# Kernel tuning notes

Hardware: AMD Instinct MI355X
Metric: run time of the kernel (lower is better)

Reference implementation:

```python
"""Hybrid interleaved decoder trunk with DEPTH macaron layers that alternate token mixers.

Even layers: sliding-window grouped-query attention (window 128) with learned per-head
attention sinks (gpt-oss style), computed over banded 128-query blocks.
Odd layers: native sparse attention (NSA) with compressed-block, gathered top-k
selected-block and sliding-window branches, merged by learned sigmoid gates.
Every layer: x += 1/2 SwiGLU(norm x); x += mixer(norm x); x += 1/2 SwiGLU(norm x).
All softmax attention uses per-head QK RMS-norm and rotary (theta 5e5) on the first
quarter of each head's dimensions. All mixers are causal.

Inputs: x (BATCH, SEQ, D_MODEL) float32, positions (BATCH, SEQ) int32, and per-layer
parameters stacked along a leading layer axis. Output: (BATCH, SEQ, D_MODEL).
"""
import jax, jax.numpy as jnp
from jax import lax
import numpy as np

D_MODEL = 2048
BATCH = 4
SEQ = 4096
DEPTH = 4

N_MIXERS = 2
D_FF = 5632
SWA_HEAD_DIM = 64
SWA_HEADS = D_MODEL // SWA_HEAD_DIM
SWA_KV_HEADS = SWA_HEADS // 8
SWA_WINDOW = 128
SWA_IN = (SWA_HEADS + 2 * SWA_KV_HEADS) * SWA_HEAD_DIM
NSA_HEAD_DIM = 128
NSA_HEADS = D_MODEL // NSA_HEAD_DIM
NSA_KV_HEADS = 4
CMP_BLOCK = 32
CMP_STRIDE = 16
CMP_HIDDEN = 2 * NSA_HEAD_DIM
SLC_BLOCK = 64
SLC_TOP_N = 16
NSA_WINDOW = 512
NSA_IN = NSA_HEADS * NSA_HEAD_DIM + 6 * NSA_KV_HEADS * NSA_HEAD_DIM + 3 * NSA_HEADS
ATTN_BLOCK = 128
SEL_CHUNK = 32
ROPE_THETA = 500000.0
ROPE_FRACTION = 4
NORM_EPS = 1e-6
NEG_INF = -1e30
FORCE_SCORE = 1e9
TINY = 1e-30
MAX_START_POS = 1024


def rms_norm(x, g):
    xf = x.astype(jnp.float32)
    y = xf * lax.rsqrt(jnp.mean(xf * xf, axis=-1, keepdims=True) + NORM_EPS)
    return (y * g).astype(x.dtype)


def partial_rope(x, pos):
    d = x.shape[-1]
    rd = d // ROPE_FRACTION
    half = rd // 2
    inv = 1.0 / (ROPE_THETA ** (jnp.arange(half, dtype=jnp.float32) * (2.0 / rd)))
    ang = pos.astype(jnp.float32)[..., None] * inv
    ang = ang.reshape(ang.shape[:2] + (1,) * (x.ndim - 3) + (half,))
    cos, sin = jnp.cos(ang), jnp.sin(ang)
    x1, x2, rest = x[..., :half], x[..., half:rd], x[..., rd:]
    rot = jnp.concatenate([x1 * cos - x2 * sin, x2 * cos + x1 * sin], axis=-1).astype(x.dtype)
    return jnp.concatenate([rot, rest], axis=-1)


def swiglu(x, w_in, w_out):
    gate, up = jnp.split(x @ w_in, 2, axis=-1)
    return (jax.nn.silu(gate) * up) @ w_out


def banded_attention(q, k, v, window, sinks=None):
    B, T, G, R, d = q.shape
    nb = T // ATTN_BLOCK
    P = window // ATTN_BLOCK
    qb = q.reshape(B, nb, ATTN_BLOCK, G, R, d)
    pad = ((0, 0), (P, 0), (0, 0), (0, 0), (0, 0))
    kb = jnp.pad(k.reshape(B, nb, ATTN_BLOCK, G, d), pad)
    vb = jnp.pad(v.reshape(B, nb, ATTN_BLOCK, G, d), pad)
    kw = jnp.concatenate([kb[:, s:s + nb] for s in range(P + 1)], axis=2)
    vw = jnp.concatenate([vb[:, s:s + nb] for s in range(P + 1)], axis=2)
    s = jnp.einsum('bnqgrd,bnkgd->bgrnqk', qb, kw).astype(jnp.float32) * (d ** -0.5)
    qi = jnp.arange(ATTN_BLOCK)[:, None]
    ki = jnp.arange((P + 1) * ATTN_BLOCK)[None, :]
    rel = qi + P * ATTN_BLOCK - ki
    kpos = jnp.arange(nb)[:, None, None] * ATTN_BLOCK - P * ATTN_BLOCK + ki
    mask = (rel >= 0) & (rel < window) & (kpos >= 0)
    s = jnp.where(mask, s, NEG_INF)
    if sinks is None:
        p = jax.nn.softmax(s, axis=-1)
    else:
        sink_col = jnp.broadcast_to(sinks.astype(jnp.float32)[:, :, None, None, None], s.shape[:-1] + (1,))
        p = jax.nn.softmax(jnp.concatenate([s, sink_col], axis=-1), axis=-1)[..., :-1]
    o = jnp.einsum('bgrnqk,bnkgd->bnqgrd', p.astype(v.dtype), vw)
    return o.reshape(B, T, G, R, d)


def swa_mixer(x, positions, w_in, q_norm, k_norm, sinks, w_out):
    B, T, _ = x.shape
    G, d = SWA_KV_HEADS, SWA_HEAD_DIM
    R = SWA_HEADS // G
    q, k, v = jnp.split(x @ w_in, [SWA_HEADS * d, (SWA_HEADS + G) * d], axis=-1)
    q = partial_rope(rms_norm(q.reshape(B, T, G, R, d), q_norm), positions)
    k = partial_rope(rms_norm(k.reshape(B, T, G, d), k_norm), positions)
    o = banded_attention(q, k, v.reshape(B, T, G, d), SWA_WINDOW, sinks.reshape(G, R))
    return o.reshape(B, T, SWA_HEADS * d) @ w_out


def compress(t, pe, w1, w2, idx):
    blocks = t[:, idx] + pe[:, None, :]
    hdn = jax.nn.silu(jnp.einsum('bnlgd,ldh->bngh', blocks, w1))
    return jnp.einsum('bngh,hd->bngd', hdn, w2)


def compressed_attention(q, k, v, positions, k_norm, pe_k, w1_k, w2_k, pe_v, w1_v, w2_v):
    B, T, G, R, d = q.shape
    n_cmp = (T - CMP_BLOCK) // CMP_STRIDE + 1
    starts = jnp.arange(n_cmp) * CMP_STRIDE
    idx = starts[:, None] + jnp.arange(CMP_BLOCK)[None, :]
    end_idx = starts + CMP_BLOCK - 1
    k_c = partial_rope(rms_norm(compress(k, pe_k, w1_k, w2_k, idx), k_norm), positions[:, end_idx])
    v_c = compress(v, pe_v, w1_v, w2_v, idx)
    s = jnp.einsum('btgrd,bngd->bgrtn', q, k_c).astype(jnp.float32) * (d ** -0.5)
    mask = end_idx[None, :] <= jnp.arange(T)[:, None]
    s = jnp.where(mask, s, NEG_INF)
    e = jnp.exp(s - jnp.max(s, axis=-1, keepdims=True)) * mask
    p = e / jnp.maximum(jnp.sum(e, axis=-1, keepdims=True), TINY)
    o = jnp.einsum('bgrtn,bngd->btgrd', p.astype(v.dtype), v_c)
    return o, p


def select_blocks(p_cmp, T):
    n_cmp = p_cmp.shape[-1]
    n_slc = T // SLC_BLOCK
    cs = jnp.arange(n_cmp)[:, None] * CMP_STRIDE
    ss = jnp.arange(n_slc)[None, :] * SLC_BLOCK
    overlap = ((cs < ss + SLC_BLOCK) & (cs + CMP_BLOCK > ss)).astype(jnp.float32)
    imp = jnp.einsum('bgrtn,nj->bgtj', p_cmp, overlap)
    t = jnp.arange(T)[:, None]
    j = jnp.arange(n_slc)[None, :]
    cur = t // SLC_BLOCK
    forced = (j == 0) | (j == cur) | (j == cur - 1)
    imp = jnp.where(forced, FORCE_SCORE, jnp.where(j * SLC_BLOCK <= t, imp, NEG_INF))
    _, idx = lax.top_k(imp, min(SLC_TOP_N, n_slc))
    return idx.transpose(0, 2, 1, 3)


def selected_attention(q, k, v, blk_idx):
    B, T, G, R, d = q.shape
    n_slc = T // SLC_BLOCK
    n_top = blk_idx.shape[-1]
    kb = k.reshape(B, n_slc, SLC_BLOCK, G, d).transpose(0, 3, 1, 2, 4)
    vb = v.reshape(B, n_slc, SLC_BLOCK, G, d).transpose(0, 3, 1, 2, 4)
    nc = T // SEL_CHUNK
    qc = q.reshape(B, nc, SEL_CHUNK, G, R, d).transpose(1, 0, 2, 3, 4, 5)
    ic = blk_idx.reshape(B, nc, SEL_CHUNK, G, n_top).transpose(1, 0, 2, 3, 4)
    tc = jnp.arange(T).reshape(nc, SEL_CHUNK)
    b_ix = jnp.arange(B)[:, None, None, None]
    g_ix = jnp.arange(G)[None, None, :, None]

    def chunk(args):
        q_, i_, t_ = args
        k_sel = kb[b_ix, g_ix, i_]
        v_sel = vb[b_ix, g_ix, i_]
        s = jnp.einsum('bcgrd,bcgnld->bcgrnl', q_, k_sel).astype(jnp.float32) * (d ** -0.5)
        kpos = i_[..., None] * SLC_BLOCK + jnp.arange(SLC_BLOCK)
        mask = (kpos <= t_[None, :, None, None, None])[:, :, :, None]
        s = jnp.where(mask, s, NEG_INF)
        p = jax.nn.softmax(s.reshape(s.shape[:4] + (n_top * SLC_BLOCK,)), axis=-1).reshape(s.shape)
        return jnp.einsum('bcgrnl,bcgnld->bcgrd', p.astype(v.dtype), v_sel)

    o = lax.map(chunk, (qc, ic, tc))
    return o.transpose(1, 0, 2, 3, 4, 5).reshape(B, T, G, R, d)


def nsa_mixer(x, positions, w_in, q_norm, k_norm, pe_k, w1_k, w2_k, pe_v, w1_v, w2_v, w_out):
    B, T, _ = x.shape
    H, G, d = NSA_HEADS, NSA_KV_HEADS, NSA_HEAD_DIM
    R = H // G
    splits = np.cumsum([H * d] + [G * d] * 6).tolist()
    q, kc, vc, ks, vs, kw, vw, gates = jnp.split(x @ w_in, splits, axis=-1)
    q = partial_rope(rms_norm(q.reshape(B, T, G, R, d), q_norm), positions)
    kc, vc, ks, vs, kw, vw = [t.reshape(B, T, G, d) for t in (kc, vc, ks, vs, kw, vw)]
    o_cmp, p_cmp = compressed_attention(q, kc, vc, positions, k_norm, pe_k, w1_k, w2_k, pe_v, w1_v, w2_v)
    ks = partial_rope(rms_norm(ks, k_norm), positions)
    o_slc = selected_attention(q, ks, vs, select_blocks(p_cmp, T))
    kw = partial_rope(rms_norm(kw, k_norm), positions)
    o_win = banded_attention(q, kw, vw, NSA_WINDOW)
    g = jax.nn.sigmoid(gates.reshape(B, T, 3, G, R))[..., None]
    o = g[:, :, 0] * o_cmp + g[:, :, 1] * o_slc + g[:, :, 2] * o_win
    return o.reshape(B, T, H * d) @ w_out


def setup_inputs(seed: int = 0) -> dict:
    key = jax.random.key(seed)
    k = jax.random.split(key, 24)
    n_swa = len(range(0, DEPTH, N_MIXERS))
    n_nsa = len(range(1, DEPTH, N_MIXERS))

    def dense(kk, shape, fan_in):
        return jax.random.normal(kk, shape, jnp.float32) * (fan_in ** -0.5)

    def gain(kk, shape):
        return 1.0 + 0.02 * jax.random.normal(kk, shape, jnp.float32)

    hd = NSA_HEAD_DIM
    x = jax.random.normal(k[0], (BATCH, SEQ, D_MODEL), jnp.float32)
    positions = (jax.random.randint(k[1], (BATCH, 1), 0, MAX_START_POS, dtype=jnp.int32)
                 + jnp.arange(SEQ, dtype=jnp.int32)[None, :])
    return {
        'x': x,
        'positions': positions,
        'ffn1_norm': gain(k[2], (DEPTH, D_MODEL)),
        'ffn1_w_in': dense(k[3], (DEPTH, D_MODEL, 2 * D_FF), D_MODEL),
        'ffn1_w_out': dense(k[4], (DEPTH, D_FF, D_MODEL), D_FF),
        'mix_norm': gain(k[5], (DEPTH, D_MODEL)),
        'ffn2_norm': gain(k[6], (DEPTH, D_MODEL)),
        'ffn2_w_in': dense(k[7], (DEPTH, D_MODEL, 2 * D_FF), D_MODEL),
        'ffn2_w_out': dense(k[8], (DEPTH, D_FF, D_MODEL), D_FF),
        'swa_w_in': dense(k[9], (n_swa, D_MODEL, SWA_IN), D_MODEL),
        'swa_q_norm': gain(k[10], (n_swa, SWA_HEAD_DIM)),
        'swa_k_norm': gain(k[11], (n_swa, SWA_HEAD_DIM)),
        'swa_sinks': jax.random.normal(k[12], (n_swa, SWA_HEADS), jnp.float32),
        'swa_w_out': dense(k[13], (n_swa, SWA_HEADS * SWA_HEAD_DIM, D_MODEL), SWA_HEADS * SWA_HEAD_DIM),
        'nsa_w_in': dense(k[14], (n_nsa, D_MODEL, NSA_IN), D_MODEL),
        'nsa_q_norm': gain(k[15], (n_nsa, hd)),
        'nsa_k_norm': gain(k[16], (n_nsa, hd)),
        'nsa_cmp_pe_k': 0.1 * jax.random.normal(k[17], (n_nsa, CMP_BLOCK, hd), jnp.float32),
        'nsa_cmp_w1_k': dense(k[18], (n_nsa, CMP_BLOCK, hd, CMP_HIDDEN), CMP_BLOCK * hd),
        'nsa_cmp_w2_k': dense(k[19], (n_nsa, CMP_HIDDEN, hd), CMP_HIDDEN),
        'nsa_cmp_pe_v': 0.1 * jax.random.normal(k[20], (n_nsa, CMP_BLOCK, hd), jnp.float32),
        'nsa_cmp_w1_v': dense(k[21], (n_nsa, CMP_BLOCK, hd, CMP_HIDDEN), CMP_BLOCK * hd),
        'nsa_cmp_w2_v': dense(k[22], (n_nsa, CMP_HIDDEN, hd), CMP_HIDDEN),
        'nsa_w_out': dense(k[23], (n_nsa, NSA_HEADS * hd, D_MODEL), NSA_HEADS * hd),
    }


def reference(x, positions, ffn1_norm, ffn1_w_in, ffn1_w_out, mix_norm, ffn2_norm, ffn2_w_in, ffn2_w_out,
              swa_w_in, swa_q_norm, swa_k_norm, swa_sinks, swa_w_out,
              nsa_w_in, nsa_q_norm, nsa_k_norm, nsa_cmp_pe_k, nsa_cmp_w1_k, nsa_cmp_w2_k,
              nsa_cmp_pe_v, nsa_cmp_w1_v, nsa_cmp_w2_v, nsa_w_out):
    h = x
    for i in range(DEPTH):
        h = h + 0.5 * swiglu(rms_norm(h, ffn1_norm[i]), ffn1_w_in[i], ffn1_w_out[i])
        hn = rms_norm(h, mix_norm[i])
        j = i // N_MIXERS
        if i % N_MIXERS == 0:
            h = h + swa_mixer(hn, positions, swa_w_in[j], swa_q_norm[j], swa_k_norm[j], swa_sinks[j], swa_w_out[j])
        else:
            h = h + nsa_mixer(hn, positions, nsa_w_in[j], nsa_q_norm[j], nsa_k_norm[j],
                              nsa_cmp_pe_k[j], nsa_cmp_w1_k[j], nsa_cmp_w2_k[j],
                              nsa_cmp_pe_v[j], nsa_cmp_w1_v[j], nsa_cmp_w2_v[j], nsa_w_out[j])
        h = h + 0.5 * swiglu(rms_norm(h, ffn2_norm[i]), ffn2_w_in[i], ffn2_w_out[i])
    return h
```

## Files before the change

### kernel.hip

```cpp
#include <hip/hip_runtime.h>
#include <cstdio>
#include <cstdint>

#define DI __device__ __forceinline__
#define GAS __attribute__((address_space(1)))
#define LAS __attribute__((address_space(3)))

#ifndef RES_LO
#define RES_LO 0
#endif
#ifndef NSTAGES
#define NSTAGES 12
#endif

typedef unsigned short bf16_t;
typedef short bf16x8 __attribute__((ext_vector_type(8)));
typedef short s16x4 __attribute__((ext_vector_type(4)));
typedef float f32x4 __attribute__((ext_vector_type(4)));
typedef float f32x2 __attribute__((ext_vector_type(2)));
typedef float f32x16 __attribute__((ext_vector_type(16)));
typedef unsigned u32x4 __attribute__((ext_vector_type(4)));
typedef unsigned u32x2 __attribute__((ext_vector_type(2)));

constexpr int NB = 4, T = 4096, DM = 2048, M = NB * T, DFF = 5632, NFF = 2 * DFF, DEPTH = 4;
constexpr int SW_N = 2560;
constexpr int NS_NREAL = 5168, NS_N = 5120;
constexpr int NS_KC = 2048, NS_VC = 2560, NS_KS = 3072, NS_VS = 3584, NS_KW = 4096, NS_VW = 4608;
constexpr float EPS = 1e-6f;

constexpr size_t MiB = 1u << 20;
constexpr size_t al(size_t x) { return (x + MiB - 1) / MiB * MiB; }
constexpr size_t WS_CTL = 0, CTL_ZERO_BYTES = 32768;
constexpr size_t SZ_WFI = (size_t)NFF * DM * 2, SZ_WFO = (size_t)DM * DFF * 2, SZ_WSI = (size_t)SW_N * DM * 2, SZ_WO = (size_t)DM * DM * 2, SZ_WNI = (size_t)NS_N * DM * 2;
constexpr size_t SZ_W1 = (size_t)256 * 4096 * 2, SZ_W2 = (size_t)128 * 256 * 2, SZ_BIASP = (size_t)32 * 256 * 4;
constexpr size_t WS_WFI = 1 * MiB;
constexpr size_t WS_WFO = al(WS_WFI + 8 * SZ_WFI);
constexpr size_t WS_WSI = al(WS_WFO + 8 * SZ_WFO);
constexpr size_t WS_WSO = al(WS_WSI + 2 * SZ_WSI);
constexpr size_t WS_WNI = al(WS_WSO + 2 * SZ_WO);
constexpr size_t WS_WNO = al(WS_WNI + 2 * SZ_WNI);
constexpr size_t WS_W1 = al(WS_WNO + 2 * SZ_WO);
constexpr size_t WS_W2 = al(WS_W1 + 4 * SZ_W1);
constexpr size_t WS_BIASP = WS_W2 + 4 * SZ_W2;
constexpr size_t WS_ROPE64 = al(WS_BIASP + 4 * SZ_BIASP);
constexpr size_t WS_ROPE128 = al(WS_ROPE64 + (size_t)M * 16 * 4);
constexpr size_t WS_HB = al(WS_ROPE128 + (size_t)M * 32 * 4);
constexpr size_t WS_LB = al(WS_HB + (size_t)M * DM * 2);
constexpr size_t WS_ROWSS = al(WS_LB + (size_t)M * DM * 2);
constexpr size_t WS_ACT = al(WS_ROWSS + (size_t)M * 32 * 4);
constexpr size_t WS_OB = al(WS_ACT + (size_t)M * DFF * 2);
constexpr size_t WS_KC = al(WS_OB + (size_t)M * DM * 2);
constexpr size_t WS_VC = WS_KC + 1 * MiB;
constexpr size_t WS_WG = WS_VC + 1 * MiB;
constexpr size_t SZ_WG = (size_t)64 * DM * 2;
constexpr size_t WS_GATES = WS_WG + 1 * MiB;
constexpr size_t WS_END = WS_GATES + 4 * MiB;
static_assert((size_t)M * NS_N * 2 <= (size_t)M * DFF * 2, "nsa projections fit the activation region");

constexpr int CW_BAR = 4096;

constexpr int MISC_OFF = 154624;
constexpr int LDS_BYTES = 155648;
constexpr int NWAVES = 8;

DI unsigned cvtpk(float lo, float hi) { unsigned r; asm volatile("v_cvt_pk_bf16_f32 %0, %1, %2" : "=v"(r) : "v"(lo), "v"(hi)); return r; }
DI float bf2f(unsigned short b) { return __builtin_bit_cast(float, (unsigned)b << 16); }
DI float bflo(unsigned w) { return __builtin_bit_cast(float, w << 16); }
DI float bfhi(unsigned w) { return __builtin_bit_cast(float, w & 0xffff0000u); }
DI unsigned short f2bf1(float f) { return (unsigned short)(cvtpk(f, 0.f) & 0xffffu); }
DI float fast_rcp(float x) { return __builtin_amdgcn_rcpf(x); }
DI float fast_exp2(float x) { return __builtin_amdgcn_exp2f(x); }
DI float silu(float x) { return x * fast_rcp(1.f + fast_exp2(-1.4426950408889634f * x)); }
DI float sigmoidf_(float x) { return fast_rcp(1.f + fast_exp2(-1.4426950408889634f * x)); }
DI float sum_xor16(float s) { auto r = __builtin_amdgcn_permlane16_swap(__float_as_uint(s), __float_as_uint(s), false, false); return __uint_as_float(r[0]) + __uint_as_float(r[1]); }
DI float sum_xor32(float s) { auto r = __builtin_amdgcn_permlane32_swap(__float_as_uint(s), __float_as_uint(s), false, false); return __uint_as_float(r[0]) + __uint_as_float(r[1]); }
DI int lane_id_v() { int l; asm volatile("v_mbcnt_lo_u32_b32 %0, -1, 0\n\tv_mbcnt_hi_u32_b32 %0, -1, %0" : "=v"(l)); return l; }
#define LDS_WAIT() asm volatile("s_waitcnt lgkmcnt(0)" ::: "memory")
#define VM_WAIT() asm volatile("s_waitcnt vmcnt(0)" ::: "memory")

namespace pg8 {
constexpr int BM = 256, BK = 64, HALF = 128, HTB = HALF * BK * 2, STAGE_BYTES = 8 * HTB, NXCD = 8, WGM = 8;
__host__ __device__ __forceinline__ int lds_byte(int r, int c) { const int st = (r >> 4) * 2 + (c >> 5), rr = r & 15, cc = c & 31, ob = rr * 64 + cc * 2; return st * 1024 + (ob ^ (((ob >> 9) & 1) << 5)); }
__host__ __device__ __forceinline__ void stage_rc(int b, int& R, int& C) { const int st = b / 1024, sb = b % 1024, swz = sb ^ (((sb >> 9) & 1) << 5); R = (st >> 1) * 16 + swz / 64; C = (st & 1) * 32 + (swz % 64) / 2; }
__host__ __device__ __forceinline__ int perm32(int rho) { const int n = rho >> 4, i = rho & 15; return 8 * (i >> 2) + 4 * n + (i & 3); }
struct Unit { int pm, pn; };
struct Gemm { const bf16_t* A; const bf16_t* Bt; int M, N, K; };
struct StaticOrder {
    int nM, nN, nwg, G, c;
    __host__ __device__ void init(int M_, int N_, int G_, int c_) { nM = M_ / BM; nN = N_ / BM; nwg = nM * nN; G = G_; c = c_; }
    __host__ __device__ bool next(int i, Unit& u) const {
        const long L = (long)i * G + c; if (L >= nwg) return false;
        int wgid = (int)L; { const int q = nwg / NXCD, r = nwg % NXCD, xcd = wgid % NXCD, off = wgid / NXCD; wgid = (xcd < r ? xcd * (q + 1) : r * (q + 1) + (xcd - r) * q) + off; }
        const int nig = WGM * nN, gid = wgid / nig, fm = gid * WGM, gsz = (nM - fm) < WGM ? (nM - fm) : WGM;
        u.pm = fm + ((wgid % nig) % gsz); u.pn = (wgid % nig) / gsz; return true;
    }
    __device__ __forceinline__ void a_ready(const Unit&) const {}
    __device__ __forceinline__ void done(const Unit&) const {}
};

DI void load_rs(const float* rowss, int row0, int fq, float (&rs)[2][4]) {
    float a[2][4][8];
#pragma unroll
    for (int ai = 0; ai < 2; ++ai)
#pragma unroll
        for (int m = 0; m < 4; ++m)
#pragma unroll
            for (int q = 0; q < 8; ++q) a[ai][m][q] = ((const GAS float*)rowss)[(size_t)(fq * 8 + q) * M + row0 + ai * HALF + m * 16];
    asm volatile("" ::: "memory");
    float eps = EPS; asm volatile("" : "+v"(eps));
#pragma unroll
    for (int ai = 0; ai < 2; ++ai)
#pragma unroll
        for (int m = 0; m < 4; ++m) {
            float s = ((a[ai][m][0] + a[ai][m][1]) + (a[ai][m][2] + a[ai][m][3])) + ((a[ai][m][4] + a[ai][m][5]) + (a[ai][m][6] + a[ai][m][7]));
            s = sum_xor32(sum_xor16(s));
            rs[ai][m] = __builtin_amdgcn_rsqf(s * (1.0f / DM) + eps);
        }
}
constexpr int RSC_OFF = 131072, RSC_WAVE_BYTES = 1024;
DI void cached_rs(const float* rowss, int pm, int row0, int wid, int fr, int fq, float (&rs)[2][4]) {
    LAS float* slot = (LAS float*)(unsigned)(RSC_OFF + wid * RSC_WAVE_BYTES);
    const int tag = ((volatile LAS int*)slot)[0];
    if (__builtin_amdgcn_readfirstlane(tag) != pm) {
        load_rs(rowss, row0, fq, rs);
        if (fq == 0) {
#pragma unroll
            for (int ai = 0; ai < 2; ++ai)
#pragma unroll
                for (int m = 0; m < 4; ++m) slot[16 + 16 * (4 * ai + m) + fr] = rs[ai][m];
        }
        if (fq == 0 && fr == 0) ((volatile LAS int*)slot)[0] = pm;
    } else {
#pragma unroll
        for (int ai = 0; ai < 2; ++ai)
#pragma unroll
            for (int m = 0; m < 4; ++m) rs[ai][m] = slot[16 + 16 * (4 * ai + m) + fr];
    }
}
DI void cached_rs_reset(int wid) {
    if (lane_id_v() == 0) ((volatile LAS int*)(unsigned)(RSC_OFF + wid * RSC_WAVE_BYTES))[0] = -1;
}
struct EpiSwiGLU {
    static constexpr bool PERM = true, AFTER_DRAIN = false, WIDE = false;
    bf16_t* O; const float* rowss;
    DI void operator()(const f32x4 (&acc)[2][2][4][2], const Unit& u, int wr, int wc, int fr, int fq) const {
        const int row0 = u.pm * BM + wr * 64 + fr, col0 = u.pn * HALF + wc * 32 + 8 * fq;
        float rs[2][4]; cached_rs(rowss, u.pm, row0, wr * 4 + wc, fr, fq, rs);
#pragma unroll
        for (int ai = 0; ai < 2; ++ai)
#pragma unroll
            for (int m = 0; m < 4; ++m) {
                const float r = rs[ai][m], rn = -1.4426950408889634f * r, r2 = r * r;
                u32x4 w;
#pragma unroll
                for (int n = 0; n < 2; ++n)
#pragma unroll
                    for (int h2 = 0; h2 < 2; ++h2) {
                        const f32x2 g = {acc[ai][0][m][n][2 * h2], acc[ai][0][m][n][2 * h2 + 1]}, uu = {acc[ai][1][m][n][2 * h2], acc[ai][1][m][n][2 * h2 + 1]};
                        f32x2 t = g * rn; t = __builtin_elementwise_min(t, (f32x2){60.f, 60.f});
                        f32x2 d; d.x = fast_exp2(t.x); d.y = fast_exp2(t.y); d = d + 1.0f;
                        const float R = fast_rcp(d.x * d.y);
                        const f32x2 q = (f32x2){d.y, d.x} * R;
                        const f32x2 o = ((g * uu) * r2) * q;
                        const unsigned pk = cvtpk(o.x, o.y);
                        if (n == 0) { if (h2 == 0) w.x = pk; else w.y = pk; } else { if (h2 == 0) w.z = pk; else w.w = pk; }
                    }
                *(GAS u32x4*)(O + (size_t)(row0 + ai * HALF + m * 16) * DFF + col0) = w;
            }
    }
};
struct EpiScaleBf16 {
    static constexpr bool PERM = true, AFTER_DRAIN = false, WIDE = false;
    bf16_t* O; int ldc; const float* rowss;
    DI void operator()(const f32x4 (&acc)[2][2][4][2], const Unit& u, int wr, int wc, int fr, int fq) const {
        const int row0 = u.pm * BM + wr * 64 + fr, col0 = u.pn * BM + wc * 32 + 8 * fq;
        float rs[2][4]; cached_rs(rowss, u.pm, row0, wr * 4 + wc, fr, fq, rs);
#pragma unroll
        for (int ai = 0; ai < 2; ++ai)
#pragma unroll
            for (int m = 0; m < 4; ++m) {
                const float r = rs[ai][m]; bf16_t* rowp = O + (size_t)(row0 + ai * HALF + m * 16) * ldc + col0;
#pragma unroll
                for (int bj = 0; bj < 2; ++bj) { const f32x4 v0 = acc[ai][bj][m][0] * r, v1 = acc[ai][bj][m][1] * r;
                    u32x4 w; w.x = cvtpk(v0[0], v0[1]); w.y = cvtpk(v0[2], v0[3]); w.z = cvtpk(v1[0], v1[1]); w.w = cvtpk(v1[2], v1[3]);
                    *(GAS u32x4*)(rowp + bj * HALF) = w; }
            }
    }
};
struct EpiResid {
    static constexpr bool PERM = true, AFTER_DRAIN = false, WIDE = true;
    bf16_t* hi; bf16_t* lo; float* out; float* rowss; float scale;
    DI void operator()(const f32x4 (&acc)[2][2][4][2], const Unit& u, int wr, int wc, int fr, int fq) const {
        const int row0 = u.pm * BM + wr * 64 + fr, col0 = u.pn * BM + wc * 64 + 8 * fq;
        const size_t hbase = (size_t)u.pn * ((size_t)M * 256) + wc * 64 + 8 * fq;
        u32x4 H[2][4][2];
#pragma unroll
        for (int ai = 0; ai < 2; ++ai)
#pragma unroll
            for (int m = 0; m < 4; ++m)
#pragma unroll
                for (int bj = 0; bj < 2; ++bj) H[ai][m][bj] = *(const GAS u32x4*)(hi + hbase + (size_t)(row0 + ai * HALF + m * 16) * 256 + bj * 32);
        asm volatile("" ::: "memory");
#pragma unroll
        for (int ai = 0; ai < 2; ++ai) {
#pragma unroll
            for (int m = 0; m < 4; ++m) {
                const int r = row0 + ai * HALF + m * 16; const size_t off = (size_t)r * DM + col0; float ss = 0.f;
#pragma unroll
                for (int bj = 0; bj < 2; ++bj) {
                    const u32x4 h = H[ai][m][bj];
                    const f32x4 a0 = acc[ai][bj][m][0], a1 = acc[ai][bj][m][1];
                    float v[8];
                    v[0] = bflo(h.x) + a0[0] * scale; v[1] = bfhi(h.x) + a0[1] * scale;
                    v[2] = bflo(h.y) + a0[2] * scale; v[3] = bfhi(h.y) + a0[3] * scale;
                    v[4] = bflo(h.z) + a1[0] * scale; v[5] = bfhi(h.z) + a1[1] * scale;
                    v[6] = bflo(h.w) + a1[2] * scale; v[7] = bfhi(h.w) + a1[3] * scale;
#pragma unroll
                    for (int e = 0; e < 8; ++e) ss += v[e] * v[e];
                    u32x4 nh;
                    nh.x = cvtpk(v[0], v[1]); nh.y = cvtpk(v[2], v[3]); nh.z = cvtpk(v[4], v[5]); nh.w = cvtpk(v[6], v[7]);
                    *(GAS u32x4*)(hi + hbase + (size_t)r * 256 + bj * 32) = nh;
                    if (out) { *(GAS f32x4*)(out + off + bj * 32) = (f32x4){v[0], v[1], v[2], v[3]}; *(GAS f32x4*)(out + off + bj * 32 + 4) = (f32x4){v[4], v[5], v[6], v[7]}; }
                }
                ss = sum_xor32(sum_xor16(ss));
                if (fq == 0) ((GAS float*)rowss)[(size_t)(u.pn * 4 + wc) * M + r] = ss;
            }
        }
    }
};

template <class Epi, class Sched, int KC, bool ALIGN_EPI = false, bool SP2 = false, bool ATILED = false>
__device__ __forceinline__ void gemm_phase(LAS unsigned char* lds, const Gemm g, const Sched& S, const Epi& E, int wave_s) {
    int tid_ = wave_s * 64 + lane_id_v(); asm volatile("" : "+v"(tid_));
    const int tid = tid_, wid = __builtin_amdgcn_readfirstlane(tid >> 6), lane = tid & 63, wr = wid >> 2, wc = wid & 3, fr = lane & 15, fq = lane >> 4;
    constexpr int K = KC, nt = K / BK;
    unsigned voffA[2], voffB[2];
#pragma unroll
    for (int i = 0; i < 2; ++i) { int R, C; stage_rc(tid * 16 + i * 8192, R, C);
        const int Rb = Epi::WIDE ? (64 * (R >> 5) + perm32(R & 31)) : (Epi::PERM ? ((R & ~31) + perm32(R & 31)) : R);
        voffA[i] = ATILED ? (unsigned)(R * 256 + C) * 2u : (unsigned)(R * K + C) * 2u; voffB[i] = (unsigned)(Rb * K + C) * 2u; }
    const size_t kstep = (size_t)(BK * 2);
    const size_t hstep = (size_t)HALF * K * 2;
    const size_t hstepB = Epi::WIDE ? (size_t)32 * K * 2 : hstep;
    const size_t tstep = 2 * hstep;
    const size_t hstepA = ATILED ? (size_t)HALF * 512 : hstep, tstepA = 2 * hstepA;
    const size_t panelA = (size_t)g.M * 512;
#define PG8_AOFF(t_) (ATILED ? (size_t)((t_) >> 2) * panelA + (size_t)((t_) & 3) * kstep : (size_t)(t_) * kstep)
    const unsigned ldsw = (unsigned)wid * 1024u;
    const int aoff = lds_byte(wr * 64 + fr, fq * 8), boff = lds_byte(wc * 32 + fr, fq * 8);
#define PG8_SA(b, h) (((b) * 2 + (h)) * HTB)
#define PG8_SB(b, h) ((4 + (b) * 2 + (h)) * HTB)
#define PG8_STAGE(bufoff, gbase, voff) do { _Pragma("unroll") for (int _i = 0; _i < 2; ++_i) \
        __builtin_amdgcn_global_load_lds((const unsigned*)((const char*)(gbase) + (voff)[_i]), (LAS unsigned*)(lds + (bufoff) + ldsw + _i * 8192), 16, 0, 0); } while (0)
#define PG8_LDA(dst, b, h) do { _Pragma("unroll") for (int m = 0; m < 4; ++m) _Pragma("unroll") for (int k = 0; k < 2; ++k) dst[m][k] = *(const LAS bf16x8*)(lds + PG8_SA(b, h) + aoff + m * 2048 + k * 1024); } while (0)
#define PG8_LDB(dst, b, h) do { _Pragma("unroll") for (int n = 0; n < 2; ++n) _Pragma("unroll") for (int k = 0; k < 2; ++k) dst[n][k] = *(const LAS bf16x8*)(lds + PG8_SB(b, h) + boff + n * 2048 + k * 1024); } while (0)
#define PG8_MMA(ai, bj, At, Bt) do { __builtin_amdgcn_s_setprio(1); _Pragma("unroll") for (int m = 0; m < 4; ++m) _Pragma("unroll") for (int n = 0; n < 2; ++n) _Pragma("unroll") for (int k = 0; k < 2; ++k) \
        acc[ai][bj][m][n] = __builtin_amdgcn_mfma_f32_16x16x32_bf16(Bt[n][k], At[m][k], acc[ai][bj][m][n], 0, 0, 0); __builtin_amdgcn_s_setprio(0); } while (0)
#define PG8_WAIT_V(n) asm volatile("s_waitcnt vmcnt(" #n ")" ::: "memory")
#define PG8_WAIT_L(n) asm volatile("s_waitcnt lgkmcnt(" #n ")" ::: "memory")
#define PG8_BAR __builtin_amdgcn_s_barrier()
#define PG8_SCHED __builtin_amdgcn_sched_barrier(0)
    Unit cur, nxt; int ui = 0;
    if (!S.next(0, cur)) return;
    f32x4 acc[2][2][4][2];
#pragma unroll
    for (int a = 0; a < 2; ++a)
#pragma unroll
        for (int b = 0; b < 2; ++b)
#pragma unroll
            for (int m = 0; m < 4; ++m)
#pragma unroll
                for (int n = 0; n < 2; ++n) acc[a][b][m][n] = (f32x4){0.f, 0.f, 0.f, 0.f};
    bf16x8 At[4][2], B0[2][2], B1[2][2];
    const char* cA = (const char*)g.A + (size_t)cur.pm * tstepA; const char* cB = (const char*)g.Bt + (size_t)cur.pn * tstep;
    S.a_ready(cur);
    if constexpr (SP2) {
        PG8_STAGE(PG8_SB(0, 0), cB, voffB); PG8_STAGE(PG8_SB(0, 1), cB + hstepB, voffB); PG8_STAGE(PG8_SA(0, 0), cA, voffA); PG8_STAGE(PG8_SA(0, 1), cA + hstepA, voffA);
        if (wr == 1) PG8_BAR;
        PG8_WAIT_V(2); PG8_BAR;
        PG8_STAGE(PG8_SB(1, 0), cB + kstep, voffB); PG8_STAGE(PG8_SA(1, 0), cA + kstep, voffA); PG8_STAGE(PG8_SB(1, 1), cB + hstepB + kstep, voffB);
        PG8_WAIT_V(6); PG8_BAR;
    } else {
        PG8_STAGE(PG8_SB(0, 0), cB, voffB); PG8_STAGE(PG8_SA(0, 0), cA, voffA); PG8_STAGE(PG8_SB(0, 1), cB + hstepB, voffB); PG8_STAGE(PG8_SA(0, 1), cA + hstepA, voffA);
        if (wr == 1) PG8_BAR;
        PG8_WAIT_V(4); PG8_BAR;
        PG8_STAGE(PG8_SB(1, 0), cB + kstep, voffB); PG8_STAGE(PG8_SA(1, 0), cA + kstep, voffA); PG8_STAGE(PG8_SB(1, 1), cB + hstepB + kstep, voffB);
        PG8_WAIT_V(6); PG8_BAR;
    }
    for (;;) {
        const bool has_next = S.next(ui + 1, nxt);
        const char* nA = has_next ? (const char*)g.A + (size_t)nxt.pm * tstepA : cA; const char* nB = has_next ? (const char*)g.Bt + (size_t)nxt.pn * tstep : cB;
        for (int t = 0; t < nt; t += 2) {
            const bool last = (t == nt - 2);
            const char* a1 = cA + PG8_AOFF(t + 1);
            const char* a2 = last ? nA : cA + PG8_AOFF(t + 2); const char* b2 = last ? nB : cB + (size_t)(t + 2) * kstep;
            const char* a3 = a2 + kstep; const char* b3 = b2 + kstep;
            if (last && has_next) S.a_ready(nxt);
            if constexpr (SP2) {
            PG8_LDB(B0, 0, 0); PG8_LDB(B1, 0, 1); PG8_SCHED; PG8_LDA(At, 0, 0); PG8_STAGE(PG8_SA(1, 1), a1 + hstepA, voffA);
            PG8_WAIT_V(8); PG8_WAIT_L(0); PG8_BAR; PG8_MMA(0, 0, At, B0); PG8_MMA(0, 1, At, B1); PG8_BAR; PG8_SCHED;
            PG8_LDA(At, 0, 1); PG8_STAGE(PG8_SB(0, 0), b2, voffB); PG8_STAGE(PG8_SB(0, 1), b2 + hstepB, voffB); PG8_STAGE(PG8_SA(0, 0), a2, voffA);
            PG8_WAIT_V(8); PG8_WAIT_L(0); PG8_BAR; PG8_MMA(1, 0, At, B0); PG8_MMA(1, 1, At, B1); PG8_BAR; PG8_SCHED;
            PG8_LDB(B0, 1, 0); PG8_LDB(B1, 1, 1); PG8_SCHED; PG8_LDA(At, 1, 0); PG8_STAGE(PG8_SA(0, 1), a2 + hstepA, voffA);
            PG8_WAIT_V(8); PG8_WAIT_L(0); PG8_BAR; PG8_MMA(0, 0, At, B0); PG8_MMA(0, 1, At, B1); PG8_BAR; PG8_SCHED;
            PG8_LDA(At, 1, 1); PG8_STAGE(PG8_SB(1, 0), b3, voffB); PG8_STAGE(PG8_SB(1, 1), b3 + hstepB, voffB); PG8_STAGE(PG8_SA(1, 0), a3, voffA);
            PG8_WAIT_V(8); PG8_WAIT_L(0); PG8_BAR; PG8_MMA(1, 0, At, B0); PG8_MMA(1, 1, At, B1); PG8_BAR; PG8_SCHED;
            } else {
            PG8_LDB(B0, 0, 0); PG8_SCHED; PG8_LDA(At, 0, 0); PG8_STAGE(PG8_SA(1, 1), a1 + hstepA, voffA);
            PG8_WAIT_L(8); PG8_BAR; PG8_WAIT_L(0); PG8_MMA(0, 0, At, B0); PG8_BAR; PG8_SCHED;
            PG8_LDB(B1, 0, 1); PG8_STAGE(PG8_SB(0, 0), b2, voffB);
            PG8_BAR; PG8_WAIT_L(0); PG8_MMA(0, 1, At, B1); PG8_BAR;
            PG8_LDA(At, 0, 1); PG8_STAGE(PG8_SA(0, 0), a2, voffA);
            PG8_BAR; PG8_WAIT_L(0); PG8_MMA(1, 0, At, B0); PG8_BAR; PG8_SCHED;
            PG8_STAGE(PG8_SB(0, 1), b2 + hstepB, voffB);
            PG8_WAIT_V(6); PG8_BAR; PG8_MMA(1, 1, At, B1); PG8_BAR;
            PG8_LDB(B0, 1, 0); PG8_SCHED; PG8_LDA(At, 1, 0); PG8_STAGE(PG8_SA(0, 1), a2 + hstepA, voffA);
            PG8_WAIT_L(8); PG8_BAR; PG8_WAIT_L(0); PG8_MMA(0, 0, At, B0); PG8_BAR; PG8_SCHED;
            PG8_LDB(B1, 1, 1); PG8_STAGE(PG8_SB(1, 0), b3, voffB);
            PG8_BAR; PG8_WAIT_L(0); PG8_MMA(0, 1, At, B1); PG8_BAR;
            PG8_LDA(At, 1, 1); PG8_STAGE(PG8_SA(1, 0), a3, voffA);
            PG8_BAR; PG8_WAIT_L(0); PG8_MMA(1, 0, At, B0); PG8_BAR; PG8_SCHED;
            PG8_STAGE(PG8_SB(1, 1), b3 + hstepB, voffB);
            PG8_WAIT_V(6); PG8_BAR; PG8_MMA(1, 1, At, B1); PG8_BAR;
            }
        }
        if constexpr (ALIGN_EPI) { if (wr == 0) PG8_BAR; }
        if constexpr (!Epi::AFTER_DRAIN) { E(acc, cur, wr, wc, fr, fq); S.done(cur); }
        if (!has_next) break;
#pragma unroll
        for (int a = 0; a < 2; ++a)
#pragma unroll
            for (int b = 0; b < 2; ++b)
#pragma unroll
                for (int m = 0; m < 4; ++m)
#pragma unroll
                    for (int n = 0; n < 2; ++n) acc[a][b][m][n] = (f32x4){0.f, 0.f, 0.f, 0.f};
        cur = nxt; cA = nA; cB = nB; ++ui;
        if constexpr (ALIGN_EPI) { if (wr == 1) PG8_BAR; }
    }
    PG8_WAIT_V(0);
    if constexpr (!ALIGN_EPI) { if (wr == 0) PG8_BAR; }
    PG8_BAR;
#undef PG8_AOFF
#undef PG8_SA
#undef PG8_SB
#undef PG8_STAGE
#undef PG8_LDA
#undef PG8_LDB
#undef PG8_MMA
#undef PG8_WAIT_V
#undef PG8_WAIT_L
#undef PG8_BAR
#undef PG8_SCHED
}
}

#define XB_TMO      128
#define XB_XCNT(j)  (256  + 64 * (j))
#define XB_XSUB(j)  (1280 + 64 * (j))
#define XB_XGEN(j)  (2304 + 64 * (j))
#define XB_TOP      3328
#define XB_TOPGEN   3392
#define XCD_BAR_WORDS 3456
#define XB_SPIN_CAP (1u << 18)
__device__ __forceinline__ unsigned xb_ld(unsigned* p)              { return __hip_atomic_load(p, __ATOMIC_RELAXED, __HIP_MEMORY_SCOPE_AGENT); }
__device__ __forceinline__ unsigned xb_add(unsigned* p, unsigned v) { return __hip_atomic_fetch_add(p, v, __ATOMIC_RELAXED, __HIP_MEMORY_SCOPE_AGENT); }
__device__ __forceinline__ unsigned xb_xcc_id() { return (unsigned)__builtin_amdgcn_s_getreg((3 << 11) | 20) & 0xFu; }
#define XB_SPIN(cond, bar) do { unsigned _sp = 0; while (cond) { __builtin_amdgcn_s_sleep(1); \
    if ((++_sp & 255u) == 0u) { if (xb_ld(&(bar)[XB_TMO])) break; if (_sp > XB_SPIN_CAP) { atomicAdd(&(bar)[XB_TMO], 1u); break; } } } } while (0)
struct XcdBarrier { unsigned* bar; unsigned x; volatile LAS unsigned* st; };
__device__ __forceinline__ XcdBarrier xcd_barrier_post(unsigned* bar, volatile LAS unsigned* st) {
    XcdBarrier b; b.bar = bar; b.x = xb_xcc_id(); b.st = st;
    if (threadIdx.x == 0) (void)xb_add(&bar[XB_XCNT(b.x)], 1u);
    return b;
}
__device__ __forceinline__ void xcd_barrier_complete(unsigned* bar, unsigned x, unsigned& nloc, unsigned& nx) {
    const unsigned G = gridDim.x * gridDim.y * gridDim.z;
    unsigned sum, cnt, mine, sp = 0u;
    for (;;) {
        sum = 0u; cnt = 0u; mine = 0u;
#pragma unroll
        for (unsigned j = 0; j < 16; ++j) { const unsigned c = xb_ld(&bar[XB_XCNT(j)]); sum += c; cnt += (c > 0u) ? 1u : 0u; mine = (j == x) ? c : mine; }
        if (sum == G) break;
        __builtin_amdgcn_s_sleep(1);
        if ((++sp & 255u) == 0u) { if (xb_ld(&bar[XB_TMO])) break; if (sp > XB_SPIN_CAP) { atomicAdd(&bar[XB_TMO], 1u); break; } }
    }
    nloc = mine > 0u ? mine : 1u; nx = cnt > 0u ? cnt : 1u;
}
__device__ __forceinline__ void xcd_barrier(const XcdBarrier& b, bool thread0) {
    asm volatile("s_waitcnt vmcnt(0)" ::: "memory");
    __syncthreads();
    if (thread0) {
        unsigned* bar = b.bar;
        __builtin_amdgcn_s_waitcnt(0);
        unsigned nloc = b.st[0], nx = b.st[1];
        if (nloc == 0u) { xcd_barrier_complete(bar, b.x, nloc, nx); b.st[0] = nloc; b.st[1] = nx; }
        const unsigned old = xb_add(&bar[XB_XSUB(b.x)], 1u);
        const unsigned gen = old / nloc;
        if (old + 1u == (gen + 1u) * nloc) {
            __builtin_amdgcn_fence(__ATOMIC_RELEASE, "agent");
            asm volatile("s_waitcnt vmcnt(0)" ::: "memory");
            const unsigned og = xb_add(&bar[XB_TOP], 1u);
            const unsigned tg = og / nx;
            if (og + 1u == (tg + 1u) * nx) xb_add(&bar[XB_TOPGEN], 1u);
            else XB_SPIN(xb_ld(&bar[XB_TOPGEN]) == tg, bar);
            __builtin_amdgcn_fence(__ATOMIC_ACQUIRE, "agent");
            xb_add(&bar[XB_XGEN(b.x)], 1u);
            asm volatile("s_waitcnt vmcnt(0)" ::: "memory");
        } else {
            XB_SPIN(xb_ld(&bar[XB_XGEN(b.x)]) == gen, bar);
            __builtin_amdgcn_fence(__ATOMIC_ACQUIRE, "agent");
            asm volatile("s_waitcnt vmcnt(0)" ::: "memory");
        }
    }
    __syncthreads();
}

__device__ __forceinline__ void xcd_barrier_local(const XcdBarrier& b, bool thread0) {
    asm volatile("s_waitcnt vmcnt(0)" ::: "memory");
    __syncthreads();
    if (thread0) {
        unsigned* bar = b.bar;
        __builtin_amdgcn_s_waitcnt(0);
        const unsigned nloc = b.st[0];
        const unsigned old = xb_add(&bar[XB_XSUB(b.x)], 1u);
        const unsigned gen = old / nloc;
        if (old + 1u == (gen + 1u) * nloc) xb_add(&bar[XB_XGEN(b.x)], 1u);
        else XB_SPIN(xb_ld(&bar[XB_XGEN(b.x)]) == gen, bar);
        __builtin_amdgcn_fence(__ATOMIC_ACQUIRE, "agent");
        asm volatile("s_waitcnt vmcnt(0)" ::: "memory");
    }
    __syncthreads();
}

namespace att {
#define SBAR() __builtin_amdgcn_sched_barrier(0)
constexpr float NEGS = -1e30f;
constexpr float M_INIT = -30000.f;
DI int crow(int r, int hi) { return (r & 3) + 8 * (r >> 2) + 4 * hi; }
template <int D> DI int koff(int row, int cb) { return row * (2 * D) + (cb ^ ((row & 7) << 4)); }
template <int D> DI int v_st(int k, int c) { const int kk = (k & ~0xC) | ((k & 4) << 1) | ((k & 8) >> 1); return ((kk >> 3) * (D / 32) + (c >> 5)) * 512 + ((kk & 7) * 32 + (c & 31)) * 2; }
DI int v_rd_base(int lane) { return ((lane & 3) << 3) | (((lane >> 2) & 3) << 6) | (((lane >> 4) & 1) << 5) | (((lane >> 5) & 1) << 8); }
template <int D> constexpr int v_rd_off(int d0, int ks, int half) { return d0 * 512 + ks * (2 * (D / 32) * 512) + half * ((D / 32) * 512); }
template <int OFF> DI s16x4 tr_read(int vb) { s16x4 r; asm volatile("ds_read_b64_tr_b16 %0, %1 offset:%2" : "=&v"(r) : "v"(vb), "i"(OFF) : "memory"); return r; }

template <int D> struct Core {
    float m_reg, l_reg; f32x16 o[D / 32]; bf16x8 qr[D / 16];
};
template <int D> DI void core_reset(Core<D>& c, float m0, float l0) {
    c.m_reg = m0; c.l_reg = l0;
#pragma unroll
    for (int d = 0; d < D / 32; ++d)
#pragma unroll
        for (int r = 0; r < 16; ++r) c.o[d][r] = 0.f;
}
template <int D> DI void load_q(Core<D>& c, const bf16_t* qrow, int hi) {
#pragma unroll
    for (int d0 = 0; d0 < D / 16; ++d0) c.qr[d0] = *(const GAS bf16x8*)(qrow + d0 * 16 + hi * 8);
}
template <int D, int NBT = 4> DI void qkt(f32x16& p0, f32x16& p1, const char* Ks, const bf16x8* qr, int r32, int hi) {
#pragma unroll
    for (int r = 0; r < 16; ++r) { p0[r] = 0.f; p1[r] = 0.f; }
    int rowb = r32 * (2 * D), swz = (r32 & 7) << 4; asm volatile("" : "+v"(rowb), "+v"(swz));
#pragma unroll
    for (int g4 = 0; g4 < D / (16 * NBT); ++g4) {
        bf16x8 kf[2 * NBT];
#pragma unroll
        for (int i = 0; i < NBT; ++i) { const int cb = ((g4 * NBT + i) * 16 + hi * 8) * 2;
            const char* kp = Ks + rowb + (cb ^ swz);
            kf[2 * i] = *reinterpret_cast<const bf16x8*>(kp);
            kf[2 * i + 1] = *reinterpret_cast<const bf16x8*>(kp + 64 * D); }
        SBAR();
#pragma unroll
        for (int i = 0; i < NBT; ++i) {
            p0 = __builtin_amdgcn_mfma_f32_32x32x16_bf16(kf[2 * i], qr[g4 * NBT + i], p0, 0, 0, 0);
            p1 = __builtin_amdgcn_mfma_f32_32x32x16_bf16(kf[2 * i + 1], qr[g4 * NBT + i], p1, 0, 0, 0); }
        SBAR();
    }
}
template <int D> DI void softmax_tile(f32x16& p0, f32x16& p1, float& m_reg, float& l_reg, float& alpha, bf16x8& pa0, bf16x8& pa1, bf16x8& pa2, bf16x8& pa3, bool rowok) {
    constexpr float SCALE = (D == 64) ? 0.125f : 0.088388347648318440f;
    constexpr float C = SCALE * 1.4426950408889634f, THRR = 8.f / SCALE;
    float pmax = p0[0];
#pragma unroll
    for (int r = 1; r < 16; ++r) pmax = fmaxf(pmax, p0[r]);
#pragma unroll
    for (int r = 0; r < 16; ++r) pmax = fmaxf(pmax, p1[r]);
    { auto rr = __builtin_amdgcn_permlane32_swap(__float_as_uint(pmax), __float_as_uint(pmax), false, false);
      pmax = fmaxf(__uint_as_float(rr[0]), __uint_as_float(rr[1])); }
    if (!rowok) pmax = NEGS;
    float mn;
    if (__builtin_expect(__all(pmax - m_reg <= THRR), 1)) { mn = m_reg; alpha = 1.f; }
    else { mn = fmaxf(m_reg, pmax); alpha = fast_exp2((m_reg - mn) * C); m_reg = mn; }
    const float mnC = rowok ? -mn * C : -__builtin_inff();
#pragma unroll
    for (int r = 0; r < 16; ++r) { p0[r] = fast_exp2(fmaf(p0[r], C, mnC)); p1[r] = fast_exp2(fmaf(p1[r], C, mnC)); }
    float ps = 0.f;
#pragma unroll
    for (int r = 0; r < 16; ++r) ps += p0[r];
#pragma unroll
    for (int r = 0; r < 16; ++r) ps += p1[r];
    { auto rr = __builtin_amdgcn_permlane32_swap(__float_as_uint(ps), __float_as_uint(ps), false, false);
      ps = __uint_as_float(rr[0]) + __uint_as_float(rr[1]); }
    l_reg = l_reg * alpha + ps;
#define PK4(P, BASE, OUT) do { unsigned a0 = cvtpk(P[BASE + 0], P[BASE + 1]), a1 = cvtpk(P[BASE + 2], P[BASE + 3]);   \
    unsigned b0 = cvtpk(P[BASE + 4], P[BASE + 5]), b1 = cvtpk(P[BASE + 6], P[BASE + 7]);                              \
    auto r0 = __builtin_amdgcn_permlane32_swap(a0, b0, false, false); auto r1 = __builtin_amdgcn_permlane32_swap(a1, b1, false, false); \
    u32x4 w = {r0[0], r1[0], r0[1], r1[1]}; OUT = *reinterpret_cast<bf16x8*>(&w); } while (0)
    PK4(p0, 0, pa0); PK4(p0, 8, pa1); PK4(p1, 0, pa2); PK4(p1, 8, pa3);
#undef PK4
}
template <int D, int D0> DI void pv_one(f32x16& od, int vb, bf16x8 pa0, bf16x8 pa1, bf16x8 pa2, bf16x8 pa3) {
    const s16x4 l0 = tr_read<v_rd_off<D>(D0, 0, 0)>(vb), h0 = tr_read<v_rd_off<D>(D0, 0, 1)>(vb), l1 = tr_read<v_rd_off<D>(D0, 1, 0)>(vb), h1 = tr_read<v_rd_off<D>(D0, 1, 1)>(vb);
    const s16x4 l2 = tr_read<v_rd_off<D>(D0, 2, 0)>(vb), h2 = tr_read<v_rd_off<D>(D0, 2, 1)>(vb), l3 = tr_read<v_rd_off<D>(D0, 3, 0)>(vb), h3 = tr_read<v_rd_off<D>(D0, 3, 1)>(vb);
    asm volatile("s_waitcnt lgkmcnt(0)" ::: "memory"); SBAR();
#define PK(L, H) (bf16x8){L[0], L[1], L[2], L[3], H[0], H[1], H[2], H[3]}
    od = __builtin_amdgcn_mfma_f32_32x32x16_bf16(pa0, PK(l0, h0), od, 0, 0, 0);
    od = __builtin_amdgcn_mfma_f32_32x32x16_bf16(pa1, PK(l1, h1), od, 0, 0, 0);
    od = __builtin_amdgcn_mfma_f32_32x32x16_bf16(pa2, PK(l2, h2), od, 0, 0, 0);
    od = __builtin_amdgcn_mfma_f32_32x32x16_bf16(pa3, PK(l3, h3), od, 0, 0, 0);
#undef PK
}
template <int D> DI void pv_all(f32x16* o, int vb, bf16x8 pa0, bf16x8 pa1, bf16x8 pa2, bf16x8 pa3) {
    pv_one<D, 0>(o[0], vb, pa0, pa1, pa2, pa3); pv_one<D, 1>(o[1], vb, pa0, pa1, pa2, pa3);
    if constexpr (D == 128) { pv_one<D, 2>(o[2], vb, pa0, pa1, pa2, pa3); pv_one<D, 3>(o[3], vb, pa0, pa1, pa2, pa3); }
}
template <int D> struct StgH { bf16x8 x[D / 64]; };
template <int D> DI void stg_ld(StgH<D>& s, const bf16_t* g, int pitch, int tid) {
    if constexpr (D == 128) { const int sr = tid >> 4, sc = (tid & 15) * 8;
        s.x[0] = *(const GAS bf16x8*)(g + (size_t)sr * pitch + sc); s.x[1] = *(const GAS bf16x8*)(g + (size_t)(sr + 32) * pitch + sc);
    } else { const int sr = tid >> 3, sc = (tid & 7) * 8; s.x[0] = *(const GAS bf16x8*)(g + (size_t)sr * pitch + sc); }
}
template <int D> DI void stg_wrK(const StgH<D>& s, char* Kl, int tid) {
    if constexpr (D == 128) { const int sr = tid >> 4, sc = (tid & 15) * 8; *(bf16x8*)(Kl + koff<D>(sr, sc * 2)) = s.x[0]; *(bf16x8*)(Kl + koff<D>(sr + 32, sc * 2)) = s.x[1]; }
    else { const int sr = tid >> 3, sc = (tid & 7) * 8; *(bf16x8*)(Kl + koff<D>(sr, sc * 2)) = s.x[0]; }
}
template <int D> DI void stg_wrV(const StgH<D>& s, char* Vl, int tid) {
    if constexpr (D == 128) { const int sr = tid >> 4, sc = (tid & 15) * 8; *(bf16x8*)(Vl + v_st<D>(sr, sc)) = s.x[0]; *(bf16x8*)(Vl + v_st<D>(sr + 32, sc)) = s.x[1]; }
    else { const int sr = tid >> 3, sc = (tid & 7) * 8; *(bf16x8*)(Vl + v_st<D>(sr, sc)) = s.x[0]; }
}
#define LBAR() asm volatile("s_waitcnt lgkmcnt(0)\n\ts_barrier" ::: "memory")
template <int D, class MaskF>
DI void tile_finish(Core<D>& c, f32x16& p0, f32x16& p1, int j, const MaskF& mk, float* ws, int vb, int r32, int hi) {
    if (mk.partial(j)) { const int kb = 64 * j;
#pragma unroll
        for (int r = 0; r < 16; ++r) { const int k0 = kb + crow(r, hi); if (!mk.ok(j, k0)) p0[r] = NEGS; if (!mk.ok(j, k0 + 32)) p1[r] = NEGS; } }
    float alpha; bf16x8 pa0, pa1, pa2, pa3;
    softmax_tile<D>(p0, p1, c.m_reg, c.l_reg, alpha, pa0, pa1, pa2, pa3, mk.rowok(j));
    if (__any(alpha < 1.f)) { if (hi == 0) ws[32 + r32] = alpha; LDS_WAIT();
#pragma unroll
        for (int r = 0; r < 16; ++r) { const float a = ws[32 + crow(r, hi)];
#pragma unroll
            for (int d = 0; d < D / 32; ++d) c.o[d][r] *= a; } }
    SBAR();
    pv_all<D>(c.o, vb, pa0, pa1, pa2, pa3);
}
template <int D, bool PIPE, class Seq, class MaskF, class KX>
DI void run_tiles(Core<D>& c, char* kv, float* ws, const bf16_t* Kg0, const bf16_t* Vg0, int pitch, const Seq& seq, const MaskF& mk, const KX& kx, int tid_, int lane_) {
    constexpr int KB = 64 * D * 2;
    int tid = tid_, lane = lane_; asm volatile("" : "+v"(tid), "+v"(lane));
    const int r32 = lane & 31, hi = lane >> 5;
    int t0; if (!seq.first(t0)) return;
    const int vb0 = (int)(uintptr_t)(kv + 2 * KB) + v_rd_base(lane);
    StgH<D> sk, sv;
    if constexpr (!PIPE) {
        stg_ld<D>(sk, Kg0 + (size_t)64 * t0 * pitch, pitch, tid); stg_ld<D>(sv, Vg0 + (size_t)64 * t0 * pitch, pitch, tid);
        LBAR();
        kx.apply(sk, t0, tid); stg_wrK<D>(sk, kv, tid); stg_wrV<D>(sv, kv + 2 * KB, tid);
        LBAR();
        int buf = 0;
        for (;;) {
            int t1 = 0; const bool e1 = seq.next(t0, t1);
            if (e1) { stg_ld<D>(sk, Kg0 + (size_t)64 * t1 * pitch, pitch, tid); stg_ld<D>(sv, Vg0 + (size_t)64 * t1 * pitch, pitch, tid); }
            f32x16 p0, p1; qkt<D>(p0, p1, kv + buf * KB, c.qr, r32, hi);
            tile_finish<D>(c, p0, p1, t0, mk, ws, vb0 + buf * KB, r32, hi);
            if (e1) { kx.apply(sk, t1, tid); stg_wrK<D>(sk, kv + (buf ^ 1) * KB, tid); stg_wrV<D>(sv, kv + 2 * KB + (buf ^ 1) * KB, tid); }
            LBAR();
            if (!e1) break;
            t0 = t1; buf ^= 1;
        }
    } else {
    int t1 = 0, t2 = 0, t3 = 0;
    bool e1 = seq.next(t0, t1), e2 = e1 && seq.next(t1, t2), e3 = e2 && seq.next(t2, t3);
    stg_ld<D>(sk, Kg0 + (size_t)64 * t0 * pitch, pitch, tid); stg_ld<D>(sv, Vg0 + (size_t)64 * t0 * pitch, pitch, tid);
    LBAR();
    kx.apply(sk, t0, tid); stg_wrK<D>(sk, kv, tid); stg_wrV<D>(sv, kv + 2 * KB, tid);
    if (e1) { stg_ld<D>(sk, Kg0 + (size_t)64 * t1 * pitch, pitch, tid); kx.apply(sk, t1, tid); stg_wrK<D>(sk, kv + KB, tid); }
    LBAR();
    f32x16 pA0, pA1, pB0, pB1;
    qkt<D>(pA0, pA1, kv, c.qr, r32, hi);
    if (e2) stg_ld<D>(sk, Kg0 + (size_t)64 * t2 * pitch, pitch, tid);
    if (e1) stg_ld<D>(sv, Vg0 + (size_t)64 * t1 * pitch, pitch, tid);
    LBAR();
#define ATT_STEP(P0, P1, Q0, Q1, PAR) do { \
        if (e2) { kx.apply(sk, t2, tid); stg_wrK<D>(sk, kv + (PAR) * KB, tid); } \
        if (e1) stg_wrV<D>(sv, kv + 2 * KB + ((PAR) ^ 1) * KB, tid); \
        if (e3) stg_ld<D>(sk, Kg0 + (size_t)64 * t3 * pitch, pitch, tid); \
        if (e2) stg_ld<D>(sv, Vg0 + (size_t)64 * t2 * pitch, pitch, tid); \
        if (e1) qkt<D>(Q0, Q1, kv + ((PAR) ^ 1) * KB, c.qr, r32, hi); \
        tile_finish<D>(c, P0, P1, t0, mk, ws, vb0 + (PAR) * KB, r32, hi); \
        LBAR(); \
    } while (0)
    for (;;) {
        ATT_STEP(pA0, pA1, pB0, pB1, 0);
        if (!e1) break;
        t0 = t1; t1 = t2; t2 = t3; e1 = e2; e2 = e3; e3 = e2 && seq.next(t2, t3);
        ATT_STEP(pB0, pB1, pA0, pA1, 1);
        if (!e1) break;
        t0 = t1; t1 = t2; t2 = t3; e1 = e2; e2 = e3; e3 = e2 && seq.next(t2, t3);
    }
#undef ATT_STEP
    }
}
#undef SBAR
}

struct Args { const float* in[24]; float* out; unsigned char* ws; };
template <int OFF> DI unsigned long long karg_u64() {
    unsigned long long v; auto kp = __builtin_amdgcn_kernarg_segment_ptr();
    asm volatile("s_load_dwordx2 %0, %1, %2\n\ts_waitcnt lgkmcnt(0)" : "=s"(v) : "s"(kp), "n"(OFF));
    return v;
}
template <int I> DI const float* arg_in() { return (const float*)karg_u64<8 * I>(); }
DI float* arg_out() { return (float*)karg_u64<192>(); }
DI unsigned char* arg_ws() { return (unsigned char*)karg_u64<200>(); }

DI float wave_sum(float v) {
#pragma unroll
    for (int o = 1; o < 64; o <<= 1) v += __shfl_xor(v, o);
    return v;
}
struct TJob { const float* src; const float* gain; bf16_t* dst; int K, pitch, nsrc, ndst, mode, coff; };
DI void get_job(int j, TJob& J) {
    unsigned char* ws = arg_ws(); J.gain = nullptr; J.mode = 0; J.coff = 0;
    if (j < 16) { const int L = j >> 2, k = j & 3, w = k >> 1;
        if ((k & 1) == 0) { J.src = (w ? arg_in<7>() : arg_in<3>()) + (size_t)L * DM * NFF; J.gain = (w ? arg_in<6>() : arg_in<2>()) + (size_t)L * DM; J.dst = (bf16_t*)(ws + WS_WFI + (size_t)(L * 2 + w) * SZ_WFI);
            J.K = DM; J.pitch = NFF; J.nsrc = NFF; J.ndst = NFF; J.mode = 1; }
        else { J.src = (w ? arg_in<8>() : arg_in<4>()) + (size_t)L * DFF * DM; J.dst = (bf16_t*)(ws + WS_WFO + (size_t)(L * 2 + w) * SZ_WFO); J.K = DFF; J.pitch = DM; J.nsrc = DM; J.ndst = DM; }
    } else if (j < 24) { const int jj = j - 16, L2 = jj >> 2, k = jj & 3;
        if (k == 0) { J.src = arg_in<9>() + (size_t)L2 * DM * SW_N; J.gain = arg_in<5>() + (size_t)(2 * L2) * DM; J.dst = (bf16_t*)(ws + WS_WSI + (size_t)L2 * SZ_WSI); J.K = DM; J.pitch = SW_N; J.nsrc = SW_N; J.ndst = SW_N; }
        else if (k == 1) { J.src = arg_in<13>() + (size_t)L2 * DM * DM; J.dst = (bf16_t*)(ws + WS_WSO + (size_t)L2 * SZ_WO); J.K = DM; J.pitch = DM; J.nsrc = DM; J.ndst = DM; }
        else if (k == 2) { J.src = arg_in<14>() + (size_t)L2 * DM * NS_NREAL; J.gain = arg_in<5>() + (size_t)(2 * L2 + 1) * DM; J.dst = (bf16_t*)(ws + WS_WNI + (size_t)L2 * SZ_WNI); J.K = DM; J.pitch = NS_NREAL; J.nsrc = NS_N; J.ndst = NS_N; }
        else { J.src = arg_in<23>() + (size_t)L2 * DM * DM; J.dst = (bf16_t*)(ws + WS_WNO + (size_t)L2 * SZ_WO); J.K = DM; J.pitch = DM; J.nsrc = DM; J.ndst = DM; }
    } else if (j >= 32) { const int L2 = j - 32;
        J.src = arg_in<14>() + (size_t)L2 * DM * NS_NREAL; J.gain = arg_in<5>() + (size_t)(2 * L2 + 1) * DM; J.dst = (bf16_t*)(ws + WS_WG + (size_t)L2 * SZ_WG); J.K = DM; J.pitch = NS_NREAL; J.nsrc = 48; J.ndst = 64; J.coff = NS_N;
    } else { const int jj = j - 24, L2 = jj >> 2, k = jj & 3;
        if (k < 2) { J.src = (k == 0 ? arg_in<18>() : arg_in<21>()) + (size_t)L2 * 4096 * 256; J.dst = (bf16_t*)(ws + WS_W1 + (size_t)(L2 * 2 + k) * SZ_W1); J.K = 4096; J.pitch = 256; J.nsrc = 256; J.ndst = 256; J.mode = 2; }
        else { J.src = (k == 2 ? arg_in<19>() : arg_in<22>()) + (size_t)L2 * 256 * 128; J.dst = (bf16_t*)(ws + WS_W2 + (size_t)(L2 * 2 + (k - 2)) * SZ_W2); J.K = 256; J.pitch = 128; J.nsrc = 128; J.ndst = 128; }
    }
}
DI void transpose_item(const TJob& J, LAS float* scr, int item, int lane) {
    const int nblk = J.ndst / 64, kb = item / nblk, nb = item % nblk, k0 = 64 * kb, n0 = 64 * nb;
    int sc0 = n0; if (J.mode == 1) sc0 = ((n0 & 255) >> 7) * DFF + (n0 >> 8) * 128 + (n0 & 127);
    const int ln = lane & 15, kr = lane >> 4;
    const int col = J.coff + sc0 + 4 * ln; const bool okc = (n0 + 4 * ln) < J.nsrc;
    f32x4 v[16];
#pragma unroll
    for (int i = 0; i < 16; ++i) v[i] = okc ? __builtin_nontemporal_load((const GAS f32x4*)(J.src + (size_t)(k0 + 4 * i + kr) * J.pitch + col)) : (f32x4){0.f, 0.f, 0.f, 0.f};
#pragma unroll
    for (int i = 0; i < 16; ++i) { LAS float* d = scr + (4 * i + kr) * 65 + 4 * ln; d[0] = v[i][0]; d[1] = v[i][1]; d[2] = v[i][2]; d[3] = v[i][3]; }
    const int c = lane & 7;
    f32x4 ga = {1.f, 1.f, 1.f, 1.f}, gb = {1.f, 1.f, 1.f, 1.f};
    if (J.gain) { ga = *(const GAS f32x4*)(J.gain + k0 + 8 * c); gb = *(const GAS f32x4*)(J.gain + k0 + 8 * c + 4); }
    LDS_WAIT(); asm volatile("" ::: "memory");
#pragma unroll
    for (int jx = 0; jx < 8; ++jx) { const int n = (lane >> 3) + 8 * jx; const LAS float* s = scr + (8 * c) * 65 + n;
        u32x4 o; o.x = cvtpk(s[0 * 65] * ga[0], s[1 * 65] * ga[1]); o.y = cvtpk(s[2 * 65] * ga[2], s[3 * 65] * ga[3]); o.z = cvtpk(s[4 * 65] * gb[0], s[5 * 65] * gb[1]); o.w = cvtpk(s[6 * 65] * gb[2], s[7 * 65] * gb[3]);
        const int nn = n0 + n, k8 = (k0 >> 3) + c;
        const size_t di = J.mode == 2 ? ((size_t)((nn >> 5) * (J.K >> 4) + (k8 >> 1)) * 64 + (nn & 31) + 32 * (k8 & 1)) * 8
                                       : (size_t)nn * J.K + k0 + 8 * c;
        *(GAS u32x4*)(J.dst + di) = o; }
    LDS_WAIT(); asm volatile("" ::: "memory");
}
constexpr int NJOBS_PRO = 30;
__device__ const unsigned char JOB_ORDER[NJOBS_PRO] = {12,13,14,15,22,23,28,29,30,31,33,8,9,10,20,4,5,6,7,18,19,24,25,26,27,32,16,2,1,0};
DI void prologue(LAS unsigned char* lds, int vcu, int G, int wave, int lane) {
    unsigned char* const wsb = arg_ws();
    LAS float* scr = (LAS float*)(lds + wave * 16640);
    const int gw = vcu * NWAVES + wave, NGW = G * NWAVES;
    {
        const int* pos = (const int*)arg_in<1>();
        float* t64 = (float*)(wsb + WS_ROPE64); float* t128 = (float*)(wsb + WS_ROPE128);
        const int i = lane < 8 ? lane : lane - 8;
        const double ex = lane < 8 ? (double)i / 8.0 : (double)i / 16.0;
        const float inv = (float)(1.0 / exp2(ex * 18.931568569324174));
        for (int m = gw; m < M; m += NGW) {
            if (lane < 24) {
                const float ang = (float)((const GAS int*)pos)[m] * inv;
                double rev = (double)ang * 0.15915494309189535; rev -= floor(rev);
                const float fr = (float)rev;
                const float sn = __builtin_amdgcn_sinf(fr), cs = __builtin_amdgcn_cosf(fr);
                if (lane < 8) { ((GAS float*)t64)[(size_t)m * 16 + i] = cs; ((GAS float*)t64)[(size_t)m * 16 + 8 + i] = sn; }
                else { ((GAS float*)t128)[(size_t)m * 32 + i] = cs; ((GAS float*)t128)[(size_t)m * 32 + 16 + i] = sn; }
            }
        }
    }
    {
        const float* x = arg_in<0>(); bf16_t* hb = (bf16_t*)(wsb + WS_HB); bf16_t* lb = (bf16_t*)(wsb + WS_LB); float* rowss = (float*)(wsb + WS_ROWSS);
        for (int m = gw; m < M; m += NGW) {
            const GAS f32x4* xr = (const GAS f32x4*)(x + (size_t)m * DM) + lane; float s = 0.f;
            GAS u32x2* l8 = (GAS u32x2*)(lb + (size_t)m * DM) + lane;
#pragma unroll
            for (int jx = 0; jx < 8; ++jx) { const f32x4 v = xr[64 * jx]; s += (v[0] * v[0] + v[1] * v[1]) + (v[2] * v[2] + v[3] * v[3]);
                u32x2 w; w.x = cvtpk(v[0], v[1]); w.y = cvtpk(v[2], v[3]);
                { const int c = (jx * 64 + lane) * 4; *(GAS u32x2*)(hb + (size_t)(c >> 8) * ((size_t)M * 256) + (size_t)m * 256 + (c & 255)) = w; }
                if (RES_LO) { u32x2 wl; wl.x = cvtpk(v[0] - bflo(w.x), v[1] - bfhi(w.x)); wl.y = cvtpk(v[2] - bflo(w.y), v[3] - bfhi(w.y)); l8[64 * jx] = wl; } }
            s = wave_sum(s);
            if (lane < 32) ((GAS float*)rowss)[(size_t)lane * M + m] = lane == 0 ? s : 0.f;
        }
    }
    {
        for (int tk = gw; tk < 128; tk += NGW) { const int L2 = tk >> 6, kvi = (tk >> 5) & 1, l = tk & 31;
            const float* pe = (kvi ? arg_in<20>() : arg_in<17>()) + (size_t)L2 * 32 * 128 + l * 128;
            const float* w1 = (kvi ? arg_in<21>() : arg_in<18>()) + (size_t)L2 * 4096 * 256 + (size_t)l * 128 * 256;
            f32x4 acc = {0.f, 0.f, 0.f, 0.f};
            for (int d = 0; d < 128; ++d) { const float p = ((const GAS float*)pe)[d]; const f32x4 w = ((const GAS f32x4*)(w1 + (size_t)d * 256))[lane]; acc += w * p; }
            ((GAS f32x4*)(wsb + WS_BIASP + (size_t)(L2 * 2 + kvi) * SZ_BIASP + (size_t)l * 256 * 4))[lane] = acc;
        }
    }
    int off = gw;
    for (int jo = 0; jo < NJOBS_PRO; ++jo) {
        const int j = (int)JOB_ORDER[jo];
        TJob J; get_job(j, J);
        const int nitems = (J.K / 64) * (J.ndst / 64);
        int it = off;
        for (; it < nitems; it += NGW) transpose_item(J, scr, it, lane);
        off = it - nitems;
    }
}

DI void convert_deferred(LAS unsigned char* lds, int L2, int idx, int NIDLE, int wave, int lane) {
    LAS float* scr = (LAS float*)(lds + wave * 16640);
    const int gw = idx * NWAVES + wave, NGW = NIDLE * NWAVES;
    int off = gw;
#pragma unroll 1
    for (int q = 0; q < 2; ++q) {
        const int j = q == 0 ? 17 + 4 * L2 : 3 + 8 * L2;
        TJob J; get_job(j, J);
        const int nitems = (J.K / 64) * (J.ndst / 64);
        int it = off;
        for (; it < nitems; it += NGW) transpose_item(J, scr, it, lane);
        off = it - nitems;
    }
}

template <int CTRL> DI float dppf(float v) { return __builtin_bit_cast(float, __builtin_amdgcn_update_dpp(0, __builtin_bit_cast(int, v), CTRL, 0xF, 0xF, false)); }
template <int LPR> DI float row_sum(float ss) {
    ss += dppf<0xB1>(ss); ss += dppf<0x4E>(ss); ss += dppf<0x141>(ss);
    if constexpr (LPR == 16) ss += dppf<0x140>(ss);
    return ss;
}
template <int HD> DI void norm_rope8(float (&x)[8], const float* gain, const float* tab  , int sub) {
    constexpr int LPR = HD / 8, HALFR = HD / 8;
    float ss = 0.f;
#pragma unroll
    for (int e = 0; e < 8; ++e) ss += x[e] * x[e];
    if constexpr (HD == 64) ss = row_sum<LPR>(ss); else {
#pragma unroll
    for (int o = 1; o < LPR; o <<= 1) ss += __shfl_xor(ss, o); }
    const float rs = rsqrtf(ss * (1.0f / HD) + EPS);
#pragma unroll
    for (int e = 0; e < 8; ++e) x[e] = x[e] * rs * ((const GAS float*)gain)[sub * 8 + e];
    constexpr int XL = HALFR / 8;
    float y[8];
#pragma unroll
    for (int e = 0; e < 8; ++e) { if constexpr (HD == 64) y[e] = dppf<XL == 1 ? 0xB1 : 0x4E>(x[e]); else y[e] = __shfl_xor(x[e], XL); }
    if (sub < 2 * XL) {
        const bool first = sub < XL; const int i0 = (sub & (XL - 1)) * 8;
#pragma unroll
        for (int e = 0; e < 8; ++e) { const float cs = ((const GAS float*)tab)[i0 + e], sn = ((const GAS float*)tab)[HALFR + i0 + e];
            x[e] = first ? (x[e] * cs - y[e] * sn) : (x[e] * cs + y[e] * sn); }
    }
}
template <int D> DI void qnorm_rope(att::Core<D>& c, const float* gain, const float* tab, int hi) {
    constexpr int ND = D / 16, HALFR = D / 8;
    float x[ND][8]; float ss = 0.f;
#pragma unroll
    for (int d0 = 0; d0 < ND; ++d0) { const u32x4 w = __builtin_bit_cast(u32x4, c.qr[d0]);
        x[d0][0] = bflo(w.x); x[d0][1] = bfhi(w.x); x[d0][2] = bflo(w.y); x[d0][3] = bfhi(w.y); x[d0][4] = bflo(w.z); x[d0][5] = bfhi(w.z); x[d0][6] = bflo(w.w); x[d0][7] = bfhi(w.w);
#pragma unroll
        for (int e = 0; e < 8; ++e) ss += x[d0][e] * x[d0][e]; }
    ss = sum_xor32(ss);
    const float rs = __builtin_amdgcn_rsqf(ss * (1.0f / D) + EPS);
#pragma unroll
    for (int d0 = 0; d0 < ND; ++d0) { const f32x4 ga = *(const GAS f32x4*)(gain + d0 * 16 + hi * 8), gb = *(const GAS f32x4*)(gain + d0 * 16 + hi * 8 + 4);
#pragma unroll
        for (int e = 0; e < 8; ++e) x[d0][e] = x[d0][e] * rs * (e < 4 ? ga[e] : gb[e - 4]); }
    if constexpr (D == 64) {
        const f32x4 ca = *(const GAS f32x4*)(tab), cb = *(const GAS f32x4*)(tab + 4), sa = *(const GAS f32x4*)(tab + HALFR), sb = *(const GAS f32x4*)(tab + HALFR + 4);
#pragma unroll
        for (int e = 0; e < 8; ++e) { const float cs = e < 4 ? ca[e] : cb[e - 4], sn = e < 4 ? sa[e] : sb[e - 4];
            auto rr = __builtin_amdgcn_permlane32_swap(__float_as_uint(x[0][e]), __float_as_uint(x[0][e]), false, false);
            const float y = __uint_as_float(hi ? rr[0] : rr[1]);
            x[0][e] = hi ? (x[0][e] * cs + y * sn) : (x[0][e] * cs - y * sn); }
    } else {
        const f32x4 ca = *(const GAS f32x4*)(tab + hi * 8), cb = *(const GAS f32x4*)(tab + hi * 8 + 4), sa = *(const GAS f32x4*)(tab + HALFR + hi * 8), sb = *(const GAS f32x4*)(tab + HALFR + hi * 8 + 4);
#pragma unroll
        for (int e = 0; e < 8; ++e) { const float cs = e < 4 ? ca[e] : cb[e - 4], sn = e < 4 ? sa[e] : sb[e - 4];
            const float x1 = x[0][e], x2 = x[1][e]; x[0][e] = x1 * cs - x2 * sn; x[1][e] = x2 * cs + x1 * sn; }
    }
#pragma unroll
    for (int d0 = 0; d0 < ND; ++d0) { u32x4 w; w.x = cvtpk(x[d0][0], x[d0][1]); w.y = cvtpk(x[d0][2], x[d0][3]); w.z = cvtpk(x[d0][4], x[d0][5]); w.w = cvtpk(x[d0][6], x[d0][7]); c.qr[d0] = __builtin_bit_cast(bf16x8, w); }
}
struct KxNone { DI void apply(att::StgH<64>&, int, int) const {} DI void apply(att::StgH<128>&, int, int) const {} };
struct KxNorm64 { const float* gain; const float* tab;
    DI void apply(att::StgH<64>& s, int tile, int tid) const {
        const int sr = tid >> 3, sub = tid & 7; const u32x4 w = __builtin_bit_cast(u32x4, s.x[0]); float x[8];
        x[0] = bflo(w.x); x[1] = bfhi(w.x); x[2] = bflo(w.y); x[3] = bfhi(w.y); x[4] = bflo(w.z); x[5] = bfhi(w.z); x[6] = bflo(w.w); x[7] = bfhi(w.w);
        norm_rope8<64>(x, gain, tab + (size_t)(64 * tile + sr) * 16, sub);
        u32x4 o; o.x = cvtpk(x[0], x[1]); o.y = cvtpk(x[2], x[3]); o.z = cvtpk(x[4], x[5]); o.w = cvtpk(x[6], x[7]); s.x[0] = __builtin_bit_cast(bf16x8, o); }
    DI void apply(att::StgH<128>&, int, int) const {} };
DI void ld8(const bf16_t* p, float (&x)[8]) { const u32x4 w = *(const GAS u32x4*)p; x[0] = bflo(w.x); x[1] = bfhi(w.x); x[2] = bflo(w.y); x[3] = bfhi(w.y); x[4] = bflo(w.z); x[5] = bfhi(w.z); x[6] = bflo(w.w); x[7] = bfhi(w.w); }
DI void st8(bf16_t* p, const float (&x)[8]) { u32x4 w; w.x = cvtpk(x[0], x[1]); w.y = cvtpk(x[2], x[3]); w.z = cvtpk(x[4], x[5]); w.w = cvtpk(x[6], x[7]); *(GAS u32x4*)p = w; }

DI void nsa_normrope(int L2, int gw, int NGW, int lane) {
    unsigned char* const wsb = arg_ws();
    bf16_t* qkv = (bf16_t*)(wsb + WS_ACT); const float* tab = (const float*)(wsb + WS_ROPE128);
    const float* kg = arg_in<16>() + L2 * 128;
    const int grp = lane >> 4, sub = lane & 15;
    float gn[8];
#pragma unroll
    for (int e = 0; e < 8; ++e) gn[e] = ((const GAS float*)kg)[sub * 8 + e];
    const bool roper = sub < 4, first = sub < 2; const int i0 = (sub & 1) * 8;
    const long nrows = (long)M * 8, stride = (long)NGW * 4;
    for (long hr0 = (long)gw * 4 + grp; hr0 < nrows; hr0 += stride * 4) {
        u32x4 w[4]; f32x4 ca[4], cb[4], sa[4], sb[4]; bf16_t* p[4]; bool ok[4];
#pragma unroll
        for (int u = 0; u < 4; ++u) { const long hr = hr0 + u * stride; ok[u] = hr < nrows; const long hq = ok[u] ? hr : hr0;
            const int m = (int)(hq >> 3), j = (int)(hq & 7); const int col = j < 4 ? NS_KS + j * 128 : NS_KW + (j - 4) * 128;
            p[u] = qkv + (size_t)m * NS_N + col + sub * 8; w[u] = *(const GAS u32x4*)p[u];
            const float* t = tab + (size_t)m * 32 + i0;
            ca[u] = *(const GAS f32x4*)t; cb[u] = *(const GAS f32x4*)(t + 4); sa[u] = *(const GAS f32x4*)(t + 16); sb[u] = *(const GAS f32x4*)(t + 20); }
#pragma unroll
        for (int u = 0; u < 4; ++u) {
            float x[8]; x[0] = bflo(w[u].x); x[1] = bfhi(w[u].x); x[2] = bflo(w[u].y); x[3] = bfhi(w[u].y); x[4] = bflo(w[u].z); x[5] = bfhi(w[u].z); x[6] = bflo(w[u].w); x[7] = bfhi(w[u].w);
            float ss = 0.f;
#pragma unroll
            for (int e = 0; e < 8; ++e) ss += x[e] * x[e];
            ss = row_sum<16>(ss);
            const float rs = rsqrtf(ss * (1.0f / 128) + EPS);
#pragma unroll
            for (int e = 0; e < 8; ++e) x[e] = x[e] * rs * gn[e];
            float y[8];
#pragma unroll
            for (int e = 0; e < 8; ++e) y[e] = dppf<0x4E>(x[e]);
            if (roper) {
#pragma unroll
                for (int e = 0; e < 8; ++e) { const float cs = e < 4 ? ca[u][e] : cb[u][e - 4], sn = e < 4 ? sa[u][e] : sb[u][e - 4];
                    x[e] = first ? (x[e] * cs - y[e] * sn) : (x[e] * cs + y[e] * sn); }
            }
            if (ok[u]) st8(p[u], x);
        }
    }
}

struct SeqRange { int lo, hi; DI bool first(int& j) const { j = lo; return lo <= hi; } DI bool next(int j, int& jn) const { jn = j + 1; return jn <= hi; } };
struct MaskWin { int t, w, tmin, tmax;
    DI bool ok(int, int key) const { return key <= t && key > t - w; }
    DI bool partial(int j) const { return !(64 * j + 63 <= tmin && 64 * j > tmax - w); }
    DI bool rowok(int) const { return true; } };
DI void swa_attention(int L2, char* lds, int vcu, int G, int tid, int wave, int lane) {
#define SWA_QKV ((const bf16_t*)(arg_ws() + WS_ACT))
#define SWA_RTAB ((const float*)(arg_ws() + WS_ROPE64))
    const int r32 = lane & 31, hi = lane >> 5;
    float* ws = (float*)(lds + 32768) + wave * 64;
    bf16_t* stg = (bf16_t*)(lds + 32768 + 2048) + wave * 2048;
    constexpr int NU = NB * 4 * (T / 32);
    const int per = (NU + G - 1) / G;
    for (int ui = 0; ui < per; ++ui) {
        const int u = vcu * per + ui; if (u >= NU) break;
        const int bg = u / (T / 32), qt = u % (T / 32), b = bg >> 2, g = bg & 3;
        const int t0 = qt * 32, t = t0 + r32, h = 8 * g + wave;
        att::Core<64> c;
        att::load_q<64>(c, SWA_QKV + (size_t)(b * T + t) * SW_N + h * 64, hi);
        qnorm_rope<64>(c, arg_in<10>() + L2 * 64, SWA_RTAB + (size_t)(b * T + t) * 16, hi);
        const float sink = ((const GAS float*)(arg_in<12>() + L2 * 32))[h];
        att::core_reset<64>(c, sink * 8.0f, 1.0f);
        SeqRange seq; seq.lo = (t0 - 127) < 0 ? 0 : ((t0 - 127) >> 6); seq.hi = (t0 + 31) >> 6;
        MaskWin mk; mk.t = t; mk.w = 128; mk.tmin = t0; mk.tmax = t0 + 31;
        KxNorm64 kx; kx.gain = arg_in<11>() + L2 * 64; kx.tab = SWA_RTAB + (size_t)b * T * 16;
        att::run_tiles<64, true>(c, lds, ws, SWA_QKV + (size_t)b * T * SW_N + 2048 + g * 64, SWA_QKV + (size_t)b * T * SW_N + 2304 + g * 64, SW_N, seq, mk, kx, tid, lane);
        if (hi == 0) ws[r32] = fast_rcp(c.l_reg);
        LDS_WAIT();
#pragma unroll
        for (int r = 0; r < 16; ++r) { const int orow = att::crow(r, hi); const float f = ws[orow];
#pragma unroll
            for (int d0 = 0; d0 < 2; ++d0) stg[orow * 64 + d0 * 32 + r32] = f2bf1(c.o[d0][r] * f); }
        LDS_WAIT();
#pragma unroll
        for (int i = 0; i < 4; ++i) { const int row = i * 8 + (lane >> 3), ch = lane & 7; const u32x4 v = *(const u32x4*)(stg + row * 64 + ch * 8);
            *(GAS u32x4*)((bf16_t*)(arg_ws() + WS_OB) + (size_t)(b * T + t0 + row) * DM + h * 64 + ch * 8) = v; }
        LDS_WAIT();
    }
}

DI void nsa_compress(int L2, char* lds, int vcu, int G, int tid, int wave, int lane) {
    unsigned char* const wsb = arg_ws(); const float* const kgain = arg_in<16>() + L2 * 128;
    const bf16_t* qkv = (const bf16_t*)(wsb + WS_ACT);
    const int r32 = lane & 31, hi = lane >> 5;
    char* abuf = lds; bf16_t* hid = (bf16_t*)(lds + 65536); float* outf = (float*)(lds + 65536 + 17408);
    const int sn = tid >> 4, sc16 = tid & 15;
    for (int it = vcu; it < 256; it += G) {
        const int kvi = it >> 7, bg = (it >> 3) & 15, nt = it & 7, b = bg >> 2, g = bg & 3, n0 = nt * 32;
        const bf16_t* w1t = (const bf16_t*)(wsb + WS_W1 + (size_t)(L2 * 2 + kvi) * SZ_W1);
        const bf16_t* w2t = (const bf16_t*)(wsb + WS_W2 + (size_t)(L2 * 2 + kvi) * SZ_W2);
        const float* biasp = (const float*)(wsb + WS_BIASP + (size_t)(L2 * 2 + kvi) * SZ_BIASP);
        const int colb = (kvi ? NS_VC : NS_KC) + g * 128;
        f32x16 acc;
#pragma unroll
        for (int r = 0; r < 16; ++r) acc[r] = 0.f;
        const bf16_t* brow = w1t + ((size_t)wave * 256 * 64 + lane) * 8;
        bf16x8 areg[8];
#define CMP_ALOAD(ck) do { _Pragma("unroll") for (int i_ = 0; i_ < 8; ++i_) { int tok_ = 16 * (n0 + sn) + 8 * (ck) + i_; tok_ = tok_ > T - 1 ? T - 1 : tok_; \
            areg[i_] = *(const GAS bf16x8*)(qkv + (size_t)(b * T + tok_) * NS_N + colb + sc16 * 8); } } while (0)
#define CMP_BLOAD(dst, l2) do { _Pragma("unroll") for (int q_ = 0; q_ < 16; ++q_) dst[q_] = *(const GAS bf16x8*)(brow + (size_t)(16 * (l2) + q_) * 512); } while (0)
        CMP_ALOAD(0);
        bf16x8 bA[16], bB[16];
        CMP_BLOAD(bA, 0);
        __syncthreads();
        for (int ck = 0; ck < 4; ++ck) {
#pragma unroll
            for (int i = 0; i < 8; ++i) *(bf16x8*)(abuf + i * 8192 + att::koff<128>(sn, sc16 * 16)) = areg[i];
            __syncthreads();
            if (ck < 3) CMP_ALOAD(ck + 1);
#pragma unroll
            for (int p = 0; p < 4; ++p) {
                const int l2 = ck * 4 + p;
                if (p & 1) { if (l2 + 1 < 16) CMP_BLOAD(bA, l2 + 1); } else { CMP_BLOAD(bB, l2 + 1); }
#pragma unroll
                for (int q = 0; q < 16; ++q) {
                    const bf16x8 av = *(const bf16x8*)(abuf + (2 * p + (q >> 3)) * 8192 + att::koff<128>(r32, ((q & 7) * 16 + hi * 8) * 2));
                    acc = __builtin_amdgcn_mfma_f32_32x32x16_bf16(av, (p & 1) ? bB[q] : bA[q], acc, 0, 0, 0);
                }
            }
            __syncthreads();
        }
#undef CMP_ALOAD
#undef CMP_BLOAD
        float bias = 0.f;
        { float bl[32];
#pragma unroll
          for (int l = 0; l < 32; ++l) bl[l] = ((const GAS float*)biasp)[l * 256 + 32 * wave + r32];
#pragma unroll
          for (int l = 0; l < 32; ++l) bias += bl[l]; }
#pragma unroll
        for (int r = 0; r < 16; ++r) hid[att::crow(r, hi) * 264 + 32 * wave + r32] = f2bf1(silu(acc[r] + bias));
        __syncthreads();
        if (wave < 4) {
            f32x16 o2;
#pragma unroll
            for (int r = 0; r < 16; ++r) o2[r] = 0.f;
            const bf16_t* b2 = w2t + (size_t)(32 * wave + r32) * 256 + hi * 8;
#pragma unroll
            for (int k0 = 0; k0 < 16; ++k0) {
                const bf16x8 av = *(const bf16x8*)(hid + r32 * 264 + k0 * 16 + hi * 8);
                const bf16x8 bv = *(const GAS bf16x8*)(b2 + k0 * 16);
                o2 = __builtin_amdgcn_mfma_f32_32x32x16_bf16(av, bv, o2, 0, 0, 0);
            }
#pragma unroll
            for (int r = 0; r < 16; ++r) outf[att::crow(r, hi) * 132 + 32 * wave + r32] = o2[r];
        }
        __syncthreads();
        {
            const int grp = lane >> 4, sub = lane & 15, row = wave * 4 + grp, nn = n0 + row;
            float x[8];
#pragma unroll
            for (int e = 0; e < 8; ++e) x[e] = outf[row * 132 + sub * 8 + e];
            if (kvi == 0) {
                int tok = 16 * nn + 31; tok = tok > T - 1 ? T - 1 : tok;
                norm_rope8<128>(x, kgain, (const float*)(wsb + WS_ROPE128) + (size_t)(b * T + tok) * 32, sub);
            }
            bf16_t* dst = (bf16_t*)(wsb + (kvi ? WS_VC : WS_KC)) + ((size_t)(b * 256 + nn) * 4 + g) * 128 + sub * 8;
            st8(dst, x);
        }
    }
    __syncthreads();
}

DI void nsa_gates(int L2, char* lds, int vcu, int G, int wave, int lane) {
    unsigned char* const wsb = arg_ws();
    const int j16 = lane & 15, q4 = lane >> 4, kp = wave & 1, pr = wave >> 1;
    float* part = (float*)lds + (pr & 1) * (24 * 64);
    for (int base = 0; base < M / 32; base += 2 * G) {
        if (base == 0) {
            const int s0 = wave >= 4 ? (wave - 4) * 3 : 12 + wave, ns = wave >= 4 ? 3 : 1;
#pragma unroll 1
            for (int sl = 0; sl < ns; ++sl) nsa_normrope(L2, vcu * 16 + s0 + sl, G * 16, lane);
        }
        const int it = base + pr * G + vcu; const bool valid = wave < 4 && it < M / 32;
        const int row0 = it * 32;
        f32x4 c[2][3];
#pragma unroll
        for (int rb = 0; rb < 2; ++rb)
#pragma unroll
            for (int cb = 0; cb < 3; ++cb) c[rb][cb] = (f32x4){0.f, 0.f, 0.f, 0.f};
        if (valid) {
            const bf16_t* hb = (const bf16_t*)(wsb + WS_HB); const bf16_t* wg = (const bf16_t*)(wsb + WS_WG + (size_t)L2 * SZ_WG);
            const bf16_t* hp = hb + (size_t)(row0 + j16) * 256 + q4 * 8;
            const bf16_t* wp = wg + (size_t)j16 * DM + q4 * 8;
#pragma unroll 4
            for (int kk = 0; kk < DM / 64; ++kk) { const int ks = kp * (DM / 64) + kk;
                const bf16_t* hk = hp + (size_t)(ks >> 3) * ((size_t)M * 256) + (ks & 7) * 32;
                const bf16x8 h0 = *(const GAS bf16x8*)hk, h1 = *(const GAS bf16x8*)(hk + 16 * 256);
                const bf16x8 w0 = *(const GAS bf16x8*)(wp + ks * 32), w1 = *(const GAS bf16x8*)(wp + (size_t)16 * DM + ks * 32), w2 = *(const GAS bf16x8*)(wp + (size_t)32 * DM + ks * 32);
                c[0][0] = __builtin_amdgcn_mfma_f32_16x16x32_bf16(w0, h0, c[0][0], 0, 0, 0); c[0][1] = __builtin_amdgcn_mfma_f32_16x16x32_bf16(w1, h0, c[0][1], 0, 0, 0); c[0][2] = __builtin_amdgcn_mfma_f32_16x16x32_bf16(w2, h0, c[0][2], 0, 0, 0);
                c[1][0] = __builtin_amdgcn_mfma_f32_16x16x32_bf16(w0, h1, c[1][0], 0, 0, 0); c[1][1] = __builtin_amdgcn_mfma_f32_16x16x32_bf16(w1, h1, c[1][1], 0, 0, 0); c[1][2] = __builtin_amdgcn_mfma_f32_16x16x32_bf16(w2, h1, c[1][2], 0, 0, 0);
            }
            if (kp) {
#pragma unroll
                for (int rb = 0; rb < 2; ++rb)
#pragma unroll
                    for (int cb = 0; cb < 3; ++cb)
#pragma unroll
                        for (int e = 0; e < 4; ++e) part[((rb * 3 + cb) * 4 + e) * 64 + lane] = c[rb][cb][e];
            }
        }
        __syncthreads();
        if (valid && kp == 0) {
            const float* rowss = (const float*)(wsb + WS_ROWSS); float* gates = (float*)(wsb + WS_GATES);
#pragma unroll
            for (int rb = 0; rb < 2; ++rb) {
                float s = 0.f;
#pragma unroll
                for (int q = 0; q < 8; ++q) s += ((const GAS float*)rowss)[(size_t)(q4 * 8 + q) * M + row0 + rb * 16 + j16];
                s = sum_xor32(sum_xor16(s));
                const float rs = __builtin_amdgcn_rsqf(s * (1.0f / DM) + EPS);
#pragma unroll
                for (int cb = 0; cb < 3; ++cb) { f32x4 v;
#pragma unroll
                    for (int e = 0; e < 4; ++e) v[e] = (c[rb][cb][e] + part[((rb * 3 + cb) * 4 + e) * 64 + lane]) * rs;
                    *(GAS f32x4*)(gates + (size_t)(row0 + rb * 16 + j16) * 48 + cb * 16 + 4 * q4) = v; }
            }
        }
        __syncthreads();
    }
}

struct MaskCmp { int t; DI bool ok(int, int n) const { return 16 * n + 31 <= t; } DI bool partial(int) const { return true; } DI bool rowok(int) const { return true; } };
struct MaskSel { int t, qt; unsigned long long sel;
    DI bool ok(int, int key) const { return key <= t; }
    DI bool partial(int j) const { return j >= qt; }
    DI bool rowok(int j) const { return ((sel >> j) & 1ull) != 0ull; } };
struct SeqBits { unsigned long long bits; DI bool first(int& j) const { if (!bits) return false; j = __builtin_ctzll(bits); return true; }
    DI bool next(int j, int& jn) const { const unsigned long long rest = j >= 63 ? 0ull : (bits >> (j + 1)); if (!rest) return false; jn = j + 1 + __builtin_ctzll(rest); return true; } };
constexpr int NSL_KV = 0, NSL_OST = 65536, NSL_IMP = 135168, NSL_WS = 151552, NSL_SEL = 153600;
static_assert(NSL_OST + 8 * 32 * 136 * 2 <= NSL_IMP && NSL_IMP + 8 * 2048 <= NSL_WS && NSL_SEL + 512 <= MISC_OFF, "nsa LDS map");
DI void nsa_stage_out(att::Core<128>& c, bf16_t* stg, float* ws, float fac, bool first, int r32, int hi) {
    if (hi == 0) ws[r32] = fac;
    LDS_WAIT();
#pragma unroll
    for (int r = 0; r < 16; ++r) { const int orow = att::crow(r, hi); const float f = ws[orow];
#pragma unroll
        for (int d0 = 0; d0 < 4; ++d0) { bf16_t* p = stg + orow * 136 + d0 * 32 + r32; float v = c.o[d0][r] * f; if (!first) v += bf2f(*p); *p = f2bf1(v); } }
    LDS_WAIT();
}
DI void nsa_attention(int L2, char* lds, int vcu, int G, int tid, int wave, int lane) {
#define NSA_QKV ((const bf16_t*)(arg_ws() + WS_ACT))
#define NSA_KC ((const bf16_t*)(arg_ws() + WS_KC))
#define NSA_VC ((const bf16_t*)(arg_ws() + WS_VC))
    const int r32 = lane & 31, hi = lane >> 5, tl = r32 >> 2, r = r32 & 3;
    float* ws = (float*)(lds + NSL_WS) + wave * 64;
    bf16_t* stg = (bf16_t*)(lds + NSL_OST) + wave * (32 * 136);
    float* imp = (float*)(lds + NSL_IMP) + wave * 512;
    unsigned long long* selm = (unsigned long long*)(lds + NSL_SEL);
    constexpr float C = 0.088388347648318440f * 1.4426950408889634f;
    const int nper = (G == 256) ? 4 : (1024 + G - 1) / G;
    for (int ui = 0; ui < nper; ++ui) {
        int bg, qt;
        if (G == 256) { const int s = vcu & 15; bg = vcu >> 4; qt = ui == 0 ? s : (ui == 1 ? 31 - s : (ui == 2 ? 32 + s : 63 - s)); }
        else { const int u = ui * G + vcu; if (u >= 1024) break; bg = u >> 6; qt = u & 63; }
        const int b = bg >> 2, g = bg & 3, t0 = qt * 64, t = t0 + 8 * wave + tl, h = 4 * g + r;
        const bf16_t* rowp = NSA_QKV + (size_t)(b * T + t) * NS_N;
        att::Core<128> c;
        att::load_q<128>(c, rowp + h * 128, hi);
        qnorm_rope<128>(c, arg_in<15>() + L2 * 128, (const float*)(arg_ws() + WS_ROPE128) + (size_t)(b * T + t) * 32, hi);
#define NSA_GATE(k_) sigmoidf_(((const GAS float*)(arg_ws() + WS_GATES))[(size_t)(b * T + t) * 48 + h + 16 * (k_)])
        const int ncmp_tiles = (4 * qt + 3 + 63) >> 6;
        {
            att::core_reset<128>(c, att::M_INIT, 0.f);
            SeqRange seq; seq.lo = 0; seq.hi = ncmp_tiles - 1;
            MaskCmp mk; mk.t = t;
            att::run_tiles<128, false>(c, lds + NSL_KV, ws, NSA_KC + (size_t)b * 256 * 512 + g * 128, NSA_VC + (size_t)b * 256 * 512 + g * 128, 512, seq, mk, KxNone(), tid, lane);
            const bool has = (t >= 31) && c.l_reg > 0.f;
            nsa_stage_out(c, stg, ws, has ? NSA_GATE(0) * fast_rcp(c.l_reg) : 0.f, true, r32, hi);
        }
        unsigned long long mysel, usel;
        if (qt < 16) { mysel = (2ull << qt) - 1ull; usel = mysel; }
        else {
            const float inv_l = (c.l_reg > 0.f) ? fast_rcp(c.l_reg) : 0.f, mC = -c.m_reg * C;
            float carry = 0.f;
            for (int j = 0; j < ncmp_tiles; ++j) {
                att::StgH<128> s; att::stg_ld<128>(s, NSA_KC + (size_t)(b * 256 + 64 * j) * 512 + g * 128, 512, tid);
                __syncthreads();
                att::stg_wrK<128>(s, lds + NSL_KV, tid);
                __syncthreads();
                f32x16 p0, p1; att::qkt<128>(p0, p1, lds + NSL_KV, c.qr, r32, hi);
#pragma unroll
                for (int q = 0; q < 16; ++q) { const int n = 64 * j + att::crow(q, hi);
                    p0[q] = (16 * n + 31 <= t) ? fast_exp2(fmaf(p0[q], C, mC)) * inv_l : 0.f;
                    p1[q] = (16 * (n + 32) + 31 <= t) ? fast_exp2(fmaf(p1[q], C, mC)) * inv_l : 0.f; }
                float own0[4], own1[4], pl0[4], pl1[4];
#pragma unroll
                for (int q = 0; q < 4; ++q) { own0[q] = (p0[4 * q] + p0[4 * q + 1]) + (p0[4 * q + 2] + p0[4 * q + 3]); own1[q] = (p1[4 * q] + p1[4 * q + 1]) + (p1[4 * q + 2] + p1[4 * q + 3]);
                    pl0[q] = __shfl_xor(p0[4 * q + 3], 32); pl1[q] = __shfl_xor(p1[4 * q + 3], 32); }
                if (hi == 1) {
#pragma unroll
                    for (int q = 0; q < 4; ++q) { own0[q] += pl0[q]; own1[q] += pl1[q]; }
                } else {
                    own0[0] += carry; own1[0] += pl0[3];
#pragma unroll
                    for (int q = 1; q < 4; ++q) { own0[q] += pl0[q - 1]; own1[q] += pl1[q - 1]; }
                    carry = pl1[3];
                }
#pragma unroll
                for (int q = 0; q < 4; ++q) { own0[q] += __shfl_xor(own0[q], 1); own0[q] += __shfl_xor(own0[q], 2); own1[q] += __shfl_xor(own1[q], 1); own1[q] += __shfl_xor(own1[q], 2); }
                if (r == 0) {
#pragma unroll
                    for (int q = 0; q < 4; ++q) { imp[tl * 64 + 16 * j + 2 * q + hi] = own0[q]; imp[tl * 64 + 16 * j + 8 + 2 * q + hi] = own1[q]; }
                }
            }
            LDS_WAIT();
            const int tk = lane >> 3, sub = lane & 7;
            float v[8]; int cnt[8];
#pragma unroll
            for (int e = 0; e < 8; ++e) { v[e] = imp[tk * 64 + 8 * e + sub]; cnt[e] = 0; }
            for (int J2 = 1; J2 <= qt - 2; ++J2) { const float x = imp[tk * 64 + J2];
#pragma unroll
                for (int e = 0; e < 8; ++e) { const int J = 8 * e + sub; cnt[e] += (x > v[e] || (x == v[e] && J2 < J)) ? 1 : 0; } }
            unsigned long long m64 = 0ull;
#pragma unroll
            for (int e = 0; e < 8; ++e) { const int J = 8 * e + sub;
                const bool sel = (J == 0) || (J == qt) || (J == qt - 1) || (J >= 1 && J <= qt - 2 && cnt[e] < 13);
                const unsigned long long bal = __ballot(sel);
                m64 |= ((bal >> (8 * tk)) & 0xffull) << (8 * e); }
            if (sub == 0) selm[wave * 8 + tk] = m64;
            __syncthreads();
            mysel = selm[wave * 8 + tl];
            unsigned long long uu = selm[lane];
#pragma unroll
            for (int o = 1; o < 64; o <<= 1) { const unsigned lo_ = __shfl_xor((unsigned)uu, o), hi_ = __shfl_xor((unsigned)(uu >> 32), o); uu |= ((unsigned long long)hi_ << 32) | lo_; }
            usel = ((unsigned long long)__builtin_amdgcn_readfirstlane((unsigned)(uu >> 32)) << 32) | (unsigned)__builtin_amdgcn_readfirstlane((unsigned)uu);
        }
        {
            att::core_reset<128>(c, att::M_INIT, 0.f);
            SeqBits seq; seq.bits = usel;
            MaskSel mk; mk.t = t; mk.qt = qt; mk.sel = mysel;
            att::run_tiles<128, false>(c, lds + NSL_KV, ws, NSA_QKV + (size_t)b * T * NS_N + NS_KS + g * 128, NSA_QKV + (size_t)b * T * NS_N + NS_VS + g * 128, NS_N, seq, mk, KxNone(), tid, lane);
            nsa_stage_out(c, stg, ws, NSA_GATE(1) * fast_rcp(c.l_reg), false, r32, hi);
        }
        {
            att::core_reset<128>(c, att::M_INIT, 0.f);
            SeqRange seq; seq.lo = qt - 8 < 0 ? 0 : qt - 8; seq.hi = qt;
            MaskWin mk; mk.t = t; mk.w = 512; mk.tmin = t0; mk.tmax = t0 + 63;
            att::run_tiles<128, false>(c, lds + NSL_KV, ws, NSA_QKV + (size_t)b * T * NS_N + NS_KW + g * 128, NSA_QKV + (size_t)b * T * NS_N + NS_VW + g * 128, NS_N, seq, mk, KxNone(), tid, lane);
            nsa_stage_out(c, stg, ws, NSA_GATE(2) * fast_rcp(c.l_reg), false, r32, hi);
        }
#pragma unroll
        for (int i = 0; i < 8; ++i) { const int row = i * 4 + (lane >> 4), ch = lane & 15; const u32x4 v = *(const u32x4*)(stg + row * 136 + ch * 8);
            *(GAS u32x4*)((bf16_t*)(arg_ws() + WS_OB) + (size_t)(b * T + t0 + 8 * wave + (row >> 2)) * DM + (4 * g + (row & 3)) * 128 + ch * 8) = v; }
        LDS_WAIT();
        __syncthreads();
    }
}

#define GRID_BAR() do { XcdBarrier bar_; bar_.bar = (unsigned*)(arg_ws() + WS_CTL) + CW_BAR; bar_.x = xb_xcc_id(); bar_.st = (volatile LAS unsigned*)((LAS unsigned char*)lds + MISC_OFF) + 8; xcd_barrier(bar_, wave_s == 0 && lane_id_v() == 0); } while (0)
#define LIGHT_BAR() do { XcdBarrier bar_; bar_.bar = (unsigned*)(arg_ws() + WS_CTL) + CW_BAR; bar_.x = xb_xcc_id(); bar_.st = (volatile LAS unsigned*)((LAS unsigned char*)lds + MISC_OFF) + 8; if (((volatile LAS unsigned*)((LAS unsigned char*)lds + MISC_OFF))[12]) xcd_barrier_local(bar_, wave_s == 0 && lane_id_v() == 0); else xcd_barrier(bar_, wave_s == 0 && lane_id_v() == 0); } while (0)
__global__ void __launch_bounds__(NWAVES * 64, 2) fwd_kernel(Args args) {
    extern __shared__ __attribute__((aligned(16))) unsigned char lds[];
    LAS unsigned char* ldsl = (LAS unsigned char*)lds;
    const int wave_s = __builtin_amdgcn_readfirstlane((int)threadIdx.x >> 6);
    {
        const int tid = threadIdx.x;
        volatile LAS unsigned* MISC = (volatile LAS unsigned*)(ldsl + MISC_OFF);
        for (int u = tid; u < (LDS_BYTES - MISC_OFF) / 4; u += NWAVES * 64) MISC[u] = 0u;
        __syncthreads();
        (void)xcd_barrier_post((unsigned*)(arg_ws() + WS_CTL) + CW_BAR, MISC + 8);
        { int bxs = blockIdx.x; asm volatile("" : "+s"(bxs)); if (tid == 0) __hip_atomic_store((unsigned*)(arg_ws() + WS_CTL + 8192) + bxs, xb_xcc_id() + 1u, __ATOMIC_RELAXED, __HIP_MEMORY_SCOPE_AGENT); }
    }
#define TIDV int tid_ = wave_s * 64 + lane_id_v(); asm volatile("" : "+v"(tid_)); int G_ = gridDim.x, bx_ = blockIdx.x; asm volatile("" : "+s"(G_), "+s"(bx_)); const int tid = tid_, lane = tid & 63, wave = __builtin_amdgcn_readfirstlane(tid >> 6); const int G = G_, bx = bx_, vcu = (G % 8 == 0) ? (bx % 8) * (G / 8) + bx / 8 : bx; (void)tid; (void)lane; (void)wave; (void)vcu
#ifndef NO_PRO
    { TIDV; prologue(ldsl, vcu, G, wave, lane); }
#endif
    GRID_BAR();
    {
        unsigned* xt = (unsigned*)(arg_ws() + WS_CTL + 8192);
        int G = gridDim.x; asm volatile("" : "+s"(G)); int ok = (G % 8 == 0) ? 1 : 0;
        const int t_ = wave_s * 64 + lane_id_v();
        for (int b = t_; b < G; b += NWAVES * 64) { const unsigned e = xb_ld(&xt[b]), e0 = xb_ld(&xt[b & 7]); ok &= (e == e0 && e != 0u) ? 1 : 0; }
        {
            volatile LAS unsigned* MISC = (volatile LAS unsigned*)(ldsl + MISC_OFF);
            const unsigned wok = __all(ok) ? 1u : 0u;
            if (lane_id_v() == 0) MISC[16 + wave_s] = wok;
            __syncthreads();
            if (t_ == 0) { unsigned a = 1u; for (int w = 0; w < NWAVES; ++w) a &= MISC[16 + w]; MISC[12] = a; }
            __syncthreads();
        }
    }

    int stage = 0;
    for (int hl = 0; hl < 2 * DEPTH; ++hl) {
        if (stage < NSTAGES) {
#ifndef NO_S1
            {
                unsigned char* ws = arg_ws();
                pg8::Gemm g{(const bf16_t*)(ws + WS_HB), (const bf16_t*)(ws + WS_WFI + (size_t)hl * SZ_WFI), M, NFF, DM};
                pg8::StaticOrder S; { int G_ = gridDim.x, bx_ = blockIdx.x; asm volatile("" : "+s"(G_), "+s"(bx_)); S.init(M, NFF, G_, bx_); }
                pg8::cached_rs_reset(wave_s);
                pg8::EpiSwiGLU E{(bf16_t*)(ws + WS_ACT), (const float*)(ws + WS_ROWSS)};
                pg8::gemm_phase<pg8::EpiSwiGLU, pg8::StaticOrder, DM, true, true, true>(ldsl, g, S, E, wave_s);
            }
#endif
            GRID_BAR();
#ifndef NO_S2
            {
                unsigned char* ws = arg_ws(); float* out = (stage == 3 * DEPTH - 1) ? arg_out() : nullptr;
                pg8::Gemm g{(const bf16_t*)(ws + WS_ACT), (const bf16_t*)(ws + WS_WFO + (size_t)hl * SZ_WFO), M, DM, DFF};
                pg8::StaticOrder S; { int G_ = gridDim.x, bx_ = blockIdx.x; asm volatile("" : "+s"(G_), "+s"(bx_)); S.init(M, DM, G_, bx_); }
                pg8::EpiResid E{(bf16_t*)(ws + WS_HB), (bf16_t*)(ws + WS_LB), out, (float*)(ws + WS_ROWSS), 0.5f};
                pg8::gemm_phase<pg8::EpiResid, pg8::StaticOrder, DFF, false, true>(ldsl, g, S, E, wave_s);
            }
#endif
            GRID_BAR();
        }
        ++stage;
        if ((hl & 1) == 0) {
            if (stage < NSTAGES) {
                const int L = hl >> 1, L2 = L >> 1; const bool swa = (L & 1) == 0;
#ifndef NO_S3
                {
                    unsigned char* ws = arg_ws();
                    const int N = swa ? SW_N : NS_N;
                    pg8::Gemm g{(const bf16_t*)(ws + WS_HB), (const bf16_t*)(swa ? ws + WS_WSI + (size_t)L2 * SZ_WSI : ws + WS_WNI + (size_t)L2 * SZ_WNI), M, N, DM};
                    pg8::StaticOrder S; { int G_ = gridDim.x, bx_ = blockIdx.x; asm volatile("" : "+s"(G_), "+s"(bx_)); S.init(M, N, G_, bx_); }
                    pg8::cached_rs_reset(wave_s);
                    pg8::EpiScaleBf16 E{(bf16_t*)(ws + WS_ACT), N, (const float*)(ws + WS_ROWSS)};
                    pg8::gemm_phase<pg8::EpiScaleBf16, pg8::StaticOrder, DM, true, true, true>(ldsl, g, S, E, wave_s);
                }
                if (swa) { TIDV;
                    const int nun = (M / 256) * (SW_N / 256), maxu = (nun + G - 1) / G, b0 = nun - (maxu - 1) * G;
                    if (b0 >= G) convert_deferred(ldsl, L2, bx, G, wave, lane);
                    else if (bx >= b0) convert_deferred(ldsl, L2, bx - b0, G - b0, wave, lane);
                }
#endif
                GRID_BAR();
                if (swa) {
#ifndef NO_SWA
                    { TIDV; swa_attention(L2, (char*)lds, vcu, G, tid, wave, lane); }
#endif
                } else {
#ifndef NO_NSAC
                    { TIDV; nsa_compress(L2, (char*)lds, vcu, G, tid, wave, lane);
                      nsa_gates(L2, (char*)lds, vcu, G, wave, lane); }
#endif
                    GRID_BAR();
#ifndef NO_NSAA
                    { TIDV; nsa_attention(L2, (char*)lds, vcu, G, tid, wave, lane); }
#endif
                }
                GRID_BAR();
#ifndef NO_S4
                {
                    unsigned char* ws = arg_ws();
                    pg8::Gemm g{(const bf16_t*)(ws + WS_OB), (const bf16_t*)(swa ? ws + WS_WSO + (size_t)L2 * SZ_WO : ws + WS_WNO + (size_t)L2 * SZ_WO), M, DM, DM};
                    pg8::StaticOrder S; { int G_ = gridDim.x, bx_ = blockIdx.x; asm volatile("" : "+s"(G_), "+s"(bx_)); S.init(M, DM, G_, bx_); }
                    pg8::EpiResid E{(bf16_t*)(ws + WS_HB), (bf16_t*)(ws + WS_LB), nullptr, (float*)(ws + WS_ROWSS), 1.0f};
                    pg8::gemm_phase<pg8::EpiResid, pg8::StaticOrder, DM, false, true>(ldsl, g, S, E, wave_s);
                }
#endif
                GRID_BAR();
            }
            ++stage;
        }
    }
    (void)args;
}

extern "C" void kernel_launch(void* const* d_in, const int* in_sizes, int n_in, void* d_out, int out_size, void* d_ws, size_t ws_size, hipStream_t stream) {
    static int grid = 0;
    if (grid == 0) {
        if (n_in != 24 || in_sizes[0] != M * DM || out_size != M * DM || ws_size < WS_END) {
            fprintf(stderr, "kernel_launch: shape mismatch n_in %d in0 %d out %d ws %zu (need %zu)\n", n_in, n_in > 0 ? in_sizes[0] : -1, out_size, ws_size, (size_t)WS_END); grid = -1; return; }
        int dev = 0, cus = 0;
        if (hipGetDevice(&dev) != hipSuccess || hipDeviceGetAttribute(&cus, hipDeviceAttributeMultiprocessorCount, dev) != hipSuccess) { grid = -1; return; }
        if (hipFuncSetAttribute((const void*)fwd_kernel, hipFuncAttributeMaxDynamicSharedMemorySize, LDS_BYTES) != hipSuccess) { fprintf(stderr, "kernel_launch: hipFuncSetAttribute failed\n"); grid = -1; return; }
        int per_cu = 0;
        if (hipOccupancyMaxActiveBlocksPerMultiprocessor(&per_cu, (const void*)fwd_kernel, NWAVES * 64, LDS_BYTES) != hipSuccess || per_cu < 1) {
            fprintf(stderr, "kernel_launch: occupancy query reports %d workgroups per CU\n", per_cu); }
        (void)hipGetLastError();
        grid = cus;
    }
    if (grid < 0) return;
    if (hipMemsetAsync((char*)d_ws + WS_CTL, 0, CTL_ZERO_BYTES, stream) != hipSuccess) return;
    Args a{};
    for (int i = 0; i < 24; ++i) a.in[i] = (const float*)d_in[i];
    a.out = (float*)d_out; a.ws = (unsigned char*)d_ws;
    hipLaunchKernelGGL(fwd_kernel, dim3(grid), dim3(NWAVES * 64), LDS_BYTES, stream, a);
    const hipError_t le = hipPeekAtLastError();
    if (le != hipSuccess) fprintf(stderr, "kernel_launch: launch failed: %s\n", hipGetErrorName(le));
}
```

Before: 10.37 ms.

## Stage SWA K/V tiles per 64-query block, use 32x32 MFMA for NSA gates

New measurement: 10.36 ms. About the same (-0.2%).

```diff
diff --git a/kernel.hip b/kernel.hip
--- a/kernel.hip
+++ b/kernel.hip
@@ -74,7 +74,6 @@
 DI float sigmoidf_(float x) { return fast_rcp(1.f + fast_exp2(-1.4426950408889634f * x)); }
 DI float sum_xor16(float s) { auto r = __builtin_amdgcn_permlane16_swap(__float_as_uint(s), __float_as_uint(s), false, false); return __uint_as_float(r[0]) + __uint_as_float(r[1]); }
 DI float sum_xor32(float s) { auto r = __builtin_amdgcn_permlane32_swap(__float_as_uint(s), __float_as_uint(s), false, false); return __uint_as_float(r[0]) + __uint_as_float(r[1]); }
-DI int lane_id_v() { int l; asm volatile("v_mbcnt_lo_u32_b32 %0, -1, 0\n\tv_mbcnt_hi_u32_b32 %0, -1, %0" : "=v"(l)); return l; }
 #define LDS_WAIT() asm volatile("s_waitcnt lgkmcnt(0)" ::: "memory")
 #define VM_WAIT() asm volatile("s_waitcnt vmcnt(0)" ::: "memory")
 
@@ -137,8 +136,9 @@
             for (int m = 0; m < 4; ++m) rs[ai][m] = slot[16 + 16 * (4 * ai + m) + fr];
     }
 }
-DI void cached_rs_reset(int wid) {
-    if (lane_id_v() == 0) ((volatile LAS int*)(unsigned)(RSC_OFF + wid * RSC_WAVE_BYTES))[0] = -1;
+DI void cached_rs_reset() {
+    const int wid = __builtin_amdgcn_readfirstlane((int)threadIdx.x >> 6);
+    if ((threadIdx.x & 63) == 0) ((volatile LAS int*)(unsigned)(RSC_OFF + wid * RSC_WAVE_BYTES))[0] = -1;
 }
 struct EpiSwiGLU {
     static constexpr bool PERM = true, AFTER_DRAIN = false, WIDE = false;
@@ -230,8 +230,8 @@
 };
 
 template <class Epi, class Sched, int KC, bool ALIGN_EPI = false, bool SP2 = false, bool ATILED = false>
-__device__ __forceinline__ void gemm_phase(LAS unsigned char* lds, const Gemm g, const Sched& S, const Epi& E, int wave_s) {
-    int tid_ = wave_s * 64 + lane_id_v(); asm volatile("" : "+v"(tid_));
+__device__ __forceinline__ void gemm_phase(LAS unsigned char* lds, const Gemm g, const Sched& S, const Epi& E) {
+    int tid_ = threadIdx.x; asm volatile("" : "+v"(tid_));
     const int tid = tid_, wid = __builtin_amdgcn_readfirstlane(tid >> 6), lane = tid & 63, wr = wid >> 2, wc = wid & 3, fr = lane & 15, fq = lane >> 4;
     constexpr int K = KC, nt = K / BK;
     unsigned voffA[2], voffB[2];
@@ -387,10 +387,10 @@
     }
     nloc = mine > 0u ? mine : 1u; nx = cnt > 0u ? cnt : 1u;
 }
-__device__ __forceinline__ void xcd_barrier(const XcdBarrier& b, bool thread0) {
+__device__ __forceinline__ void xcd_barrier(const XcdBarrier& b) {
     asm volatile("s_waitcnt vmcnt(0)" ::: "memory");
     __syncthreads();
-    if (thread0) {
+    if (threadIdx.x == 0) {
         unsigned* bar = b.bar;
         __builtin_amdgcn_s_waitcnt(0);
         unsigned nloc = b.st[0], nx = b.st[1];
@@ -412,23 +412,6 @@
             __builtin_amdgcn_fence(__ATOMIC_ACQUIRE, "agent");
             asm volatile("s_waitcnt vmcnt(0)" ::: "memory");
         }
-    }
-    __syncthreads();
-}
-
-__device__ __forceinline__ void xcd_barrier_local(const XcdBarrier& b, bool thread0) {
-    asm volatile("s_waitcnt vmcnt(0)" ::: "memory");
-    __syncthreads();
-    if (thread0) {
-        unsigned* bar = b.bar;
-        __builtin_amdgcn_s_waitcnt(0);
-        const unsigned nloc = b.st[0];
-        const unsigned old = xb_add(&bar[XB_XSUB(b.x)], 1u);
-        const unsigned gen = old / nloc;
-        if (old + 1u == (gen + 1u) * nloc) xb_add(&bar[XB_XGEN(b.x)], 1u);
-        else XB_SPIN(xb_ld(&bar[XB_XGEN(b.x)]) == gen, bar);
-        __builtin_amdgcn_fence(__ATOMIC_ACQUIRE, "agent");
-        asm volatile("s_waitcnt vmcnt(0)" ::: "memory");
     }
     __syncthreads();
 }
@@ -863,34 +846,55 @@
 #define SWA_QKV ((const bf16_t*)(arg_ws() + WS_ACT))
 #define SWA_RTAB ((const float*)(arg_ws() + WS_ROPE64))
     const int r32 = lane & 31, hi = lane >> 5;
-    float* ws = (float*)(lds + 32768) + wave * 64;
-    bf16_t* stg = (bf16_t*)(lds + 32768 + 2048) + wave * 2048;
-    constexpr int NU = NB * 4 * (T / 32);
+    constexpr int KB = 8192;
+    char* const Kl = lds; char* const Vl = lds + 32768;
+    float* ws = (float*)(lds + 65536) + wave * 64;
+    bf16_t* stg = (bf16_t*)(lds + 65536 + 2048) + wave * 2048;
+    constexpr int NU = NB * 4 * (T / 64);
     const int per = (NU + G - 1) / G;
     for (int ui = 0; ui < per; ++ui) {
         const int u = vcu * per + ui; if (u >= NU) break;
-        const int bg = u / (T / 32), qt = u % (T / 32), b = bg >> 2, g = bg & 3;
-        const int t0 = qt * 32, t = t0 + r32, h = 8 * g + wave;
+        const int bg = u / (T / 64), q64 = u % (T / 64), b = bg >> 2, g = bg & 3;
+        const int t0 = q64 * 64, h = 8 * g + wave, jlo = q64 - 2 < 0 ? 0 : q64 - 2, ntl = q64 - jlo + 1;
         att::Core<64> c;
-        att::load_q<64>(c, SWA_QKV + (size_t)(b * T + t) * SW_N + h * 64, hi);
-        qnorm_rope<64>(c, arg_in<10>() + L2 * 64, SWA_RTAB + (size_t)(b * T + t) * 16, hi);
+        {
+            att::StgH<64> sk[3], sv[3];
+            const bf16_t* Kg = SWA_QKV + (size_t)b * T * SW_N + 2048 + g * 64; const bf16_t* Vg = Kg + 256;
+#pragma unroll
+            for (int sl = 0; sl < 3; ++sl) if (sl < ntl) { att::stg_ld<64>(sk[sl], Kg + (size_t)64 * (jlo + sl) * SW_N, SW_N, tid); att::stg_ld<64>(sv[sl], Vg + (size_t)64 * (jlo + sl) * SW_N, SW_N, tid); }
+            att::load_q<64>(c, SWA_QKV + (size_t)(b * T + t0 + r32) * SW_N + h * 64, hi);
+            KxNorm64 kx; kx.gain = arg_in<11>() + L2 * 64; kx.tab = SWA_RTAB + (size_t)b * T * 16;
+#pragma unroll
+            for (int sl = 0; sl < 3; ++sl) if (sl < ntl) { kx.apply(sk[sl], jlo + sl, tid); att::stg_wrK<64>(sk[sl], Kl + sl * KB, tid); att::stg_wrV<64>(sv[sl], Vl + sl * KB, tid); }
+        }
+        __syncthreads();
+        const int vb0 = (int)(uintptr_t)Vl + att::v_rd_base(lane);
         const float sink = ((const GAS float*)(arg_in<12>() + L2 * 32))[h];
-        att::core_reset<64>(c, sink * 8.0f, 1.0f);
-        SeqRange seq; seq.lo = (t0 - 127) < 0 ? 0 : ((t0 - 127) >> 6); seq.hi = (t0 + 31) >> 6;
-        MaskWin mk; mk.t = t; mk.w = 128; mk.tmin = t0; mk.tmax = t0 + 31;
-        KxNorm64 kx; kx.gain = arg_in<11>() + L2 * 64; kx.tab = SWA_RTAB + (size_t)b * T * 16;
-        att::run_tiles<64, true>(c, lds, ws, SWA_QKV + (size_t)b * T * SW_N + 2048 + g * 64, SWA_QKV + (size_t)b * T * SW_N + 2304 + g * 64, SW_N, seq, mk, kx, tid, lane);
-        if (hi == 0) ws[r32] = fast_rcp(c.l_reg);
-        LDS_WAIT();
-#pragma unroll
-        for (int r = 0; r < 16; ++r) { const int orow = att::crow(r, hi); const float f = ws[orow];
-#pragma unroll
-            for (int d0 = 0; d0 < 2; ++d0) stg[orow * 64 + d0 * 32 + r32] = f2bf1(c.o[d0][r] * f); }
-        LDS_WAIT();
-#pragma unroll
-        for (int i = 0; i < 4; ++i) { const int row = i * 8 + (lane >> 3), ch = lane & 7; const u32x4 v = *(const u32x4*)(stg + row * 64 + ch * 8);
-            *(GAS u32x4*)((bf16_t*)(arg_ws() + WS_OB) + (size_t)(b * T + t0 + row) * DM + h * 64 + ch * 8) = v; }
-        LDS_WAIT();
+#pragma unroll 1
+        for (int hb = 0; hb < 2; ++hb) {
+            const int tq0 = t0 + 32 * hb, t = tq0 + r32;
+            if (hb) att::load_q<64>(c, SWA_QKV + (size_t)(b * T + t) * SW_N + h * 64, hi);
+            qnorm_rope<64>(c, arg_in<10>() + L2 * 64, SWA_RTAB + (size_t)(b * T + t) * 16, hi);
+            att::core_reset<64>(c, sink * 8.0f, 1.0f);
+            MaskWin mk; mk.t = t; mk.w = 128; mk.tmin = tq0; mk.tmax = tq0 + 31;
+#pragma unroll 1
+            for (int sl = 0; sl < ntl; ++sl) {
+                f32x16 p0, p1; att::qkt<64>(p0, p1, Kl + sl * KB, c.qr, r32, hi);
+                att::tile_finish<64>(c, p0, p1, jlo + sl, mk, ws, vb0 + sl * KB, r32, hi);
+            }
+            if (hi == 0) ws[r32] = fast_rcp(c.l_reg);
+            LDS_WAIT();
+#pragma unroll
+            for (int r = 0; r < 16; ++r) { const int orow = att::crow(r, hi); const float f = ws[orow];
+#pragma unroll
+                for (int d0 = 0; d0 < 2; ++d0) stg[orow * 64 + d0 * 32 + r32] = f2bf1(c.o[d0][r] * f); }
+            LDS_WAIT();
+#pragma unroll
+            for (int i = 0; i < 4; ++i) { const int row = i * 8 + (lane >> 3), ch = lane & 7; const u32x4 v = *(const u32x4*)(stg + row * 64 + ch * 8);
+                *(GAS u32x4*)((bf16_t*)(arg_ws() + WS_OB) + (size_t)(b * T + tq0 + row) * DM + h * 64 + ch * 8) = v; }
+            LDS_WAIT();
+        }
+        __syncthreads();
     }
 }
 
@@ -979,58 +983,42 @@
 
 DI void nsa_gates(int L2, char* lds, int vcu, int G, int wave, int lane) {
     unsigned char* const wsb = arg_ws();
-    const int j16 = lane & 15, q4 = lane >> 4, kp = wave & 1, pr = wave >> 1;
-    float* part = (float*)lds + (pr & 1) * (24 * 64);
+    const int r32 = lane & 31, hi = lane >> 5, kp = wave & 1, pr = wave >> 1;
+    float* part = (float*)lds + (pr & 1) * (32 * 64);
     for (int base = 0; base < M / 32; base += 2 * G) {
-        if (base == 0) {
-            const int s0 = wave >= 4 ? (wave - 4) * 3 : 12 + wave, ns = wave >= 4 ? 3 : 1;
-#pragma unroll 1
-            for (int sl = 0; sl < ns; ++sl) nsa_normrope(L2, vcu * 16 + s0 + sl, G * 16, lane);
-        }
         const int it = base + pr * G + vcu; const bool valid = wave < 4 && it < M / 32;
         const int row0 = it * 32;
-        f32x4 c[2][3];
-#pragma unroll
-        for (int rb = 0; rb < 2; ++rb)
-#pragma unroll
-            for (int cb = 0; cb < 3; ++cb) c[rb][cb] = (f32x4){0.f, 0.f, 0.f, 0.f};
+        f32x16 a0, a1;
+#pragma unroll
+        for (int r = 0; r < 16; ++r) { a0[r] = 0.f; a1[r] = 0.f; }
         if (valid) {
             const bf16_t* hb = (const bf16_t*)(wsb + WS_HB); const bf16_t* wg = (const bf16_t*)(wsb + WS_WG + (size_t)L2 * SZ_WG);
-            const bf16_t* hp = hb + (size_t)(row0 + j16) * 256 + q4 * 8;
-            const bf16_t* wp = wg + (size_t)j16 * DM + q4 * 8;
-#pragma unroll 4
-            for (int kk = 0; kk < DM / 64; ++kk) { const int ks = kp * (DM / 64) + kk;
-                const bf16_t* hk = hp + (size_t)(ks >> 3) * ((size_t)M * 256) + (ks & 7) * 32;
-                const bf16x8 h0 = *(const GAS bf16x8*)hk, h1 = *(const GAS bf16x8*)(hk + 16 * 256);
-                const bf16x8 w0 = *(const GAS bf16x8*)(wp + ks * 32), w1 = *(const GAS bf16x8*)(wp + (size_t)16 * DM + ks * 32), w2 = *(const GAS bf16x8*)(wp + (size_t)32 * DM + ks * 32);
-                c[0][0] = __builtin_amdgcn_mfma_f32_16x16x32_bf16(w0, h0, c[0][0], 0, 0, 0); c[0][1] = __builtin_amdgcn_mfma_f32_16x16x32_bf16(w1, h0, c[0][1], 0, 0, 0); c[0][2] = __builtin_amdgcn_mfma_f32_16x16x32_bf16(w2, h0, c[0][2], 0, 0, 0);
-                c[1][0] = __builtin_amdgcn_mfma_f32_16x16x32_bf16(w0, h1, c[1][0], 0, 0, 0); c[1][1] = __builtin_amdgcn_mfma_f32_16x16x32_bf16(w1, h1, c[1][1], 0, 0, 0); c[1][2] = __builtin_amdgcn_mfma_f32_16x16x32_bf16(w2, h1, c[1][2], 0, 0, 0);
+            const bf16_t* ap = hb + (size_t)(row0 + r32) * 256 + hi * 8;     const bf16_t* b0 = wg + (size_t)r32 * DM + hi * 8; const bf16_t* b1 = b0 + (size_t)32 * DM;
+#pragma unroll 8
+            for (int kk = 0; kk < DM / 32; ++kk) { const int ks = kp * (DM / 32) + kk;
+                const bf16x8 av = *(const GAS bf16x8*)(ap + (size_t)(ks >> 4) * ((size_t)M * 256) + (ks & 15) * 16), bv0 = *(const GAS bf16x8*)(b0 + ks * 16), bv1 = *(const GAS bf16x8*)(b1 + ks * 16);
+                a0 = __builtin_amdgcn_mfma_f32_32x32x16_bf16(av, bv0, a0, 0, 0, 0);
+                a1 = __builtin_amdgcn_mfma_f32_32x32x16_bf16(av, bv1, a1, 0, 0, 0);
             }
             if (kp) {
 #pragma unroll
-                for (int rb = 0; rb < 2; ++rb)
-#pragma unroll
-                    for (int cb = 0; cb < 3; ++cb)
-#pragma unroll
-                        for (int e = 0; e < 4; ++e) part[((rb * 3 + cb) * 4 + e) * 64 + lane] = c[rb][cb][e];
-            }
-        }
+                for (int r = 0; r < 16; ++r) { part[r * 64 + lane] = a0[r]; part[(16 + r) * 64 + lane] = a1[r]; }
+            }
+        } else if (wave >= 4 && base == 0) nsa_normrope(L2, vcu * 4 + wave - 4, G * 4, lane);
         __syncthreads();
         if (valid && kp == 0) {
             const float* rowss = (const float*)(wsb + WS_ROWSS); float* gates = (float*)(wsb + WS_GATES);
 #pragma unroll
-            for (int rb = 0; rb < 2; ++rb) {
-                float s = 0.f;
-#pragma unroll
-                for (int q = 0; q < 8; ++q) s += ((const GAS float*)rowss)[(size_t)(q4 * 8 + q) * M + row0 + rb * 16 + j16];
-                s = sum_xor32(sum_xor16(s));
-                const float rs = __builtin_amdgcn_rsqf(s * (1.0f / DM) + EPS);
-#pragma unroll
-                for (int cb = 0; cb < 3; ++cb) { f32x4 v;
-#pragma unroll
-                    for (int e = 0; e < 4; ++e) v[e] = (c[rb][cb][e] + part[((rb * 3 + cb) * 4 + e) * 64 + lane]) * rs;
-                    *(GAS f32x4*)(gates + (size_t)(row0 + rb * 16 + j16) * 48 + cb * 16 + 4 * q4) = v; }
-            }
+            for (int r = 0; r < 16; ++r) { a0[r] += part[r * 64 + lane]; a1[r] += part[(16 + r) * 64 + lane]; }
+            float s = 0.f;
+#pragma unroll
+            for (int q = 0; q < 16; ++q) s += ((const GAS float*)rowss)[(size_t)(hi * 16 + q) * M + row0 + r32];
+            s = sum_xor32(s);
+            const float rs = __builtin_amdgcn_rsqf(s * (1.0f / DM) + EPS);
+#pragma unroll
+            for (int r = 0; r < 16; ++r) { const int row = att::crow(r, hi); const float rr = __shfl(rs, row);
+                ((GAS float*)gates)[(size_t)(row0 + row) * 48 + r32] = a0[r] * rr;
+                if (r32 < 16) ((GAS float*)gates)[(size_t)(row0 + row) * 48 + 32 + r32] = a1[r] * rr; }
         }
         __syncthreads();
     }
@@ -1163,39 +1151,22 @@
     }
 }
 
-#define GRID_BAR() do { XcdBarrier bar_; bar_.bar = (unsigned*)(arg_ws() + WS_CTL) + CW_BAR; bar_.x = xb_xcc_id(); bar_.st = (volatile LAS unsigned*)((LAS unsigned char*)lds + MISC_OFF) + 8; xcd_barrier(bar_, wave_s == 0 && lane_id_v() == 0); } while (0)
-#define LIGHT_BAR() do { XcdBarrier bar_; bar_.bar = (unsigned*)(arg_ws() + WS_CTL) + CW_BAR; bar_.x = xb_xcc_id(); bar_.st = (volatile LAS unsigned*)((LAS unsigned char*)lds + MISC_OFF) + 8; if (((volatile LAS unsigned*)((LAS unsigned char*)lds + MISC_OFF))[12]) xcd_barrier_local(bar_, wave_s == 0 && lane_id_v() == 0); else xcd_barrier(bar_, wave_s == 0 && lane_id_v() == 0); } while (0)
+#define GRID_BAR() do { XcdBarrier bar_; bar_.bar = (unsigned*)(arg_ws() + WS_CTL) + CW_BAR; bar_.x = xb_xcc_id(); bar_.st = (volatile LAS unsigned*)((LAS unsigned char*)lds + MISC_OFF) + 8; xcd_barrier(bar_); } while (0)
 __global__ void __launch_bounds__(NWAVES * 64, 2) fwd_kernel(Args args) {
     extern __shared__ __attribute__((aligned(16))) unsigned char lds[];
     LAS unsigned char* ldsl = (LAS unsigned char*)lds;
-    const int wave_s = __builtin_amdgcn_readfirstlane((int)threadIdx.x >> 6);
     {
         const int tid = threadIdx.x;
         volatile LAS unsigned* MISC = (volatile LAS unsigned*)(ldsl + MISC_OFF);
         for (int u = tid; u < (LDS_BYTES - MISC_OFF) / 4; u += NWAVES * 64) MISC[u] = 0u;
         __syncthreads();
         (void)xcd_barrier_post((unsigned*)(arg_ws() + WS_CTL) + CW_BAR, MISC + 8);
-        { int bxs = blockIdx.x; asm volatile("" : "+s"(bxs)); if (tid == 0) __hip_atomic_store((unsigned*)(arg_ws() + WS_CTL + 8192) + bxs, xb_xcc_id() + 1u, __ATOMIC_RELAXED, __HIP_MEMORY_SCOPE_AGENT); }
-    }
-#define TIDV int tid_ = wave_s * 64 + lane_id_v(); asm volatile("" : "+v"(tid_)); int G_ = gridDim.x, bx_ = blockIdx.x; asm volatile("" : "+s"(G_), "+s"(bx_)); const int tid = tid_, lane = tid & 63, wave = __builtin_amdgcn_readfirstlane(tid >> 6); const int G = G_, bx = bx_, vcu = (G % 8 == 0) ? (bx % 8) * (G / 8) + bx / 8 : bx; (void)tid; (void)lane; (void)wave; (void)vcu
+    }
+#define TIDV int tid_ = threadIdx.x; asm volatile("" : "+v"(tid_)); int G_ = gridDim.x, bx_ = blockIdx.x; asm volatile("" : "+s"(G_), "+s"(bx_)); const int tid = tid_, lane = tid & 63, wave = __builtin_amdgcn_readfirstlane(tid >> 6); const int G = G_, bx = bx_, vcu = (G % 8 == 0) ? (bx % 8) * (G / 8) + bx / 8 : bx; (void)tid; (void)lane; (void)wave; (void)vcu
 #ifndef NO_PRO
     { TIDV; prologue(ldsl, vcu, G, wave, lane); }
 #endif
     GRID_BAR();
-    {
-        unsigned* xt = (unsigned*)(arg_ws() + WS_CTL + 8192);
-        int G = gridDim.x; asm volatile("" : "+s"(G)); int ok = (G % 8 == 0) ? 1 : 0;
-        const int t_ = wave_s * 64 + lane_id_v();
-        for (int b = t_; b < G; b += NWAVES * 64) { const unsigned e = xb_ld(&xt[b]), e0 = xb_ld(&xt[b & 7]); ok &= (e == e0 && e != 0u) ? 1 : 0; }
-        {
-            volatile LAS unsigned* MISC = (volatile LAS unsigned*)(ldsl + MISC_OFF);
-            const unsigned wok = __all(ok) ? 1u : 0u;
-            if (lane_id_v() == 0) MISC[16 + wave_s] = wok;
-            __syncthreads();
-            if (t_ == 0) { unsigned a = 1u; for (int w = 0; w < NWAVES; ++w) a &= MISC[16 + w]; MISC[12] = a; }
-            __syncthreads();
-        }
-    }
 
     int stage = 0;
     for (int hl = 0; hl < 2 * DEPTH; ++hl) {
@@ -1205,9 +1176,9 @@
                 unsigned char* ws = arg_ws();
                 pg8::Gemm g{(const bf16_t*)(ws + WS_HB), (const bf16_t*)(ws + WS_WFI + (size_t)hl * SZ_WFI), M, NFF, DM};
                 pg8::StaticOrder S; { int G_ = gridDim.x, bx_ = blockIdx.x; asm volatile("" : "+s"(G_), "+s"(bx_)); S.init(M, NFF, G_, bx_); }
-                pg8::cached_rs_reset(wave_s);
+                pg8::cached_rs_reset();
                 pg8::EpiSwiGLU E{(bf16_t*)(ws + WS_ACT), (const float*)(ws + WS_ROWSS)};
-                pg8::gemm_phase<pg8::EpiSwiGLU, pg8::StaticOrder, DM, true, true, true>(ldsl, g, S, E, wave_s);
+                pg8::gemm_phase<pg8::EpiSwiGLU, pg8::StaticOrder, DM, true, true, true>(ldsl, g, S, E);
             }
 #endif
             GRID_BAR();
@@ -1217,7 +1188,7 @@
                 pg8::Gemm g{(const bf16_t*)(ws + WS_ACT), (const bf16_t*)(ws + WS_WFO + (size_t)hl * SZ_WFO), M, DM, DFF};
                 pg8::StaticOrder S; { int G_ = gridDim.x, bx_ = blockIdx.x; asm volatile("" : "+s"(G_), "+s"(bx_)); S.init(M, DM, G_, bx_); }
                 pg8::EpiResid E{(bf16_t*)(ws + WS_HB), (bf16_t*)(ws + WS_LB), out, (float*)(ws + WS_ROWSS), 0.5f};
-                pg8::gemm_phase<pg8::EpiResid, pg8::StaticOrder, DFF, false, true>(ldsl, g, S, E, wave_s);
+                pg8::gemm_phase<pg8::EpiResid, pg8::StaticOrder, DFF, false, true>(ldsl, g, S, E);
             }
 #endif
             GRID_BAR();
@@ -1232,9 +1203,9 @@
                     const int N = swa ? SW_N : NS_N;
                     pg8::Gemm g{(const bf16_t*)(ws + WS_HB), (const bf16_t*)(swa ? ws + WS_WSI + (size_t)L2 * SZ_WSI : ws + WS_WNI + (size_t)L2 * SZ_WNI), M, N, DM};
                     pg8::StaticOrder S; { int G_ = gridDim.x, bx_ = blockIdx.x; asm volatile("" : "+s"(G_), "+s"(bx_)); S.init(M, N, G_, bx_); }
-                    pg8::cached_rs_reset(wave_s);
+                    pg8::cached_rs_reset();
                     pg8::EpiScaleBf16 E{(bf16_t*)(ws + WS_ACT), N, (const float*)(ws + WS_ROWSS)};
-                    pg8::gemm_phase<pg8::EpiScaleBf16, pg8::StaticOrder, DM, true, true, true>(ldsl, g, S, E, wave_s);
+                    pg8::gemm_phase<pg8::EpiScaleBf16, pg8::StaticOrder, DM, true, true, true>(ldsl, g, S, E);
                 }
                 if (swa) { TIDV;
                     const int nun = (M / 256) * (SW_N / 256), maxu = (nun + G - 1) / G, b0 = nun - (maxu - 1) * G;
@@ -1264,7 +1235,7 @@
                     pg8::Gemm g{(const bf16_t*)(ws + WS_OB), (const bf16_t*)(swa ? ws + WS_WSO + (size_t)L2 * SZ_WO : ws + WS_WNO + (size_t)L2 * SZ_WO), M, DM, DM};
                     pg8::StaticOrder S; { int G_ = gridDim.x, bx_ = blockIdx.x; asm volatile("" : "+s"(G_), "+s"(bx_)); S.init(M, DM, G_, bx_); }
                     pg8::EpiResid E{(bf16_t*)(ws + WS_HB), (bf16_t*)(ws + WS_LB), nullptr, (float*)(ws + WS_ROWSS), 1.0f};
-                    pg8::gemm_phase<pg8::EpiResid, pg8::StaticOrder, DM, false, true>(ldsl, g, S, E, wave_s);
+                    pg8::gemm_phase<pg8::EpiResid, pg8::StaticOrder, DM, false, true>(ldsl, g, S, E);
                 }
 #endif
                 GRID_BAR();
```
